# Kernel optimization log

Hardware: AMD Instinct MI355X
Metric: run time of the kernel (lower is better)

Reference implementation:

```python
"""Hybrid decoder trunk: DEPTH layers, each a single conditioned mixer sub-layer with parallel head groups.

Per layer (Hymba-style parallel head groups, sandwich norm, adaLN conditioning):
  shift, scale, gate = split(SiLU(c) @ W_mod + b_mod)
  h = RMSNorm_pre(x) * (1 + scale) + shift
  one combined input projection h @ W_in -> columns partitioned among three head groups:
    A: sliding-window (128) grouped-query softmax attention with rotary and learned per-head sinks
    B: multi-scale retention (RetNet), chunkwise-recurrent form, own rotation + per-head decay
    C: gated linear attention (GLA), chunked, low-rank data-dependent key-channel decay
  every branch output * SiLU(gate path of the same width); B and C are per-head RMS-normalised first
  y = concat(A, B, C) @ W_out
  x = x + gate * RMSNorm_post(y)

Inputs: x (BATCH, SEQ, D_MODEL) f32, c (BATCH, D_MODEL) f32, positions (BATCH, SEQ) int32,
per-layer parameters stacked on a leading DEPTH axis.
Output: (BATCH, SEQ, D_MODEL).
"""
import jax, jax.numpy as jnp
from jax import lax
import numpy as np

D_MODEL = 1024
BATCH = 8
SEQ = 2048
DEPTH = 2

HEAD_DIM = 64
ATTN_HEADS = 8
ATTN_KV_HEADS = 2
ATTN_GROUP = ATTN_HEADS // ATTN_KV_HEADS
WINDOW = 128
ATTN_BLOCK = 128
ROPE_THETA = 10000.0

RET_HEADS = 4
RET_DK = 64
RET_DV = 64
RET_CHUNK = 128

GLA_HEADS = 4
GLA_DK = 32
GLA_DV = 64
GLA_CHUNK = 64
GLA_GATE_RANK = 16
GLA_GATE_NORMALIZER = 16.0

EPS = 1e-6

ATTN_W = ATTN_HEADS * HEAD_DIM
RET_W = RET_HEADS * RET_DV
GLA_W = GLA_HEADS * GLA_DV
D_MIX = ATTN_W + RET_W + GLA_W

IN_SIZES = (
    ATTN_HEADS * HEAD_DIM, ATTN_KV_HEADS * HEAD_DIM, ATTN_KV_HEADS * HEAD_DIM, ATTN_W,
    RET_HEADS * RET_DK, RET_HEADS * RET_DK, RET_HEADS * RET_DV, RET_W,
    GLA_HEADS * GLA_DK, GLA_HEADS * GLA_DK, GLA_HEADS * GLA_DV, GLA_W,
    GLA_GATE_RANK,
)
D_IN = sum(IN_SIZES)
IN_SPLITS = [int(s) for s in np.cumsum(IN_SIZES)[:-1]]


def rms_norm(x, gain=None):
    xf = x.astype(jnp.float32)
    y = xf * lax.rsqrt(jnp.mean(xf * xf, axis=-1, keepdims=True) + EPS)
    if gain is not None:
        y = y * gain.astype(jnp.float32)
    return y.astype(x.dtype)


def apply_rotary(x, positions, inv_freq):
    ang = positions.astype(jnp.float32)[..., None] * inv_freq
    cos = jnp.cos(ang)[:, :, None, :]
    sin = jnp.sin(ang)[:, :, None, :]
    x1, x2 = jnp.split(x.astype(jnp.float32), 2, axis=-1)
    out = jnp.concatenate([x1 * cos - x2 * sin, x2 * cos + x1 * sin], axis=-1)
    return out.astype(x.dtype)


def sliding_window_attention(q, k, v, sinks):
    B, S, H, D = q.shape
    nb = S // ATTN_BLOCK
    qb = q.reshape(B, nb, ATTN_BLOCK, ATTN_KV_HEADS, ATTN_GROUP, D)
    kb = k.reshape(B, nb, ATTN_BLOCK, ATTN_KV_HEADS, D)
    vb = v.reshape(B, nb, ATTN_BLOCK, ATTN_KV_HEADS, D)

    def with_prev(t):
        prev = jnp.pad(t, ((0, 0), (1, 0), (0, 0), (0, 0), (0, 0)))[:, :-1]
        return jnp.concatenate([prev, t], axis=2)

    kk, vv = with_prev(kb), with_prev(vb)
    s = jnp.einsum('bnqhgd,bnkhd->bnhgqk', qb, kk).astype(jnp.float32) * (D ** -0.5)
    i = jnp.arange(ATTN_BLOCK)[:, None]
    j = jnp.arange(2 * ATTN_BLOCK)[None, :]
    rel = i + ATTN_BLOCK - j
    kpos = (jnp.arange(nb)[:, None] - 1) * ATTN_BLOCK + jnp.arange(2 * ATTN_BLOCK)[None, :]
    valid = ((rel >= 0) & (rel < WINDOW))[None] & (kpos >= 0)[:, None, :]
    s = jnp.where(valid[None, :, None, None], s, -1e30)
    sink = sinks.astype(jnp.float32).reshape(ATTN_KV_HEADS, ATTN_GROUP)[None, None, :, :, None, None]
    sink = jnp.broadcast_to(sink, s.shape[:-1] + (1,))
    p = jax.nn.softmax(jnp.concatenate([s, sink], axis=-1), axis=-1)[..., :-1]
    o = jnp.einsum('bnhgqk,bnkhd->bnqhgd', p.astype(v.dtype), vv)
    return o.reshape(B, S, H * D)


def retention(q, k, v):
    B, S, H, Dk = q.shape
    Dv = v.shape[-1]
    C = RET_CHUNK
    nc = S // C
    f32 = jnp.float32
    log_g = jnp.log(1.0 - 2.0 ** (-5.0 - jnp.arange(H, dtype=f32)))
    idx = jnp.arange(C, dtype=f32)
    diff = idx[:, None] - idx[None, :]
    dmask = jnp.where(diff >= 0, jnp.exp(log_g[:, None, None] * jnp.maximum(diff, 0.0)), 0.0)
    q_decay = jnp.exp(log_g[:, None] * (idx + 1.0))[..., None]
    k_decay = jnp.exp(log_g[:, None] * (C - 1.0 - idx))[..., None]
    chunk_decay = jnp.exp(log_g * C)[:, None, None]

    def to_chunks(t):
        return t.astype(f32).reshape(B, nc, C, H, t.shape[-1]).transpose(1, 0, 3, 2, 4)

    qc, kc, vc = to_chunks(q), to_chunks(k * (Dk ** -0.5)), to_chunks(v)

    def step(state, inp):
        qi, ki, vi = inp
        sc = jnp.einsum('bhid,bhjd->bhij', qi, ki) * dmask
        intra = jnp.einsum('bhij,bhjv->bhiv', sc, vi)
        inter = jnp.einsum('bhid,bhdv->bhiv', qi * q_decay, state)
        new_state = chunk_decay * state + jnp.einsum('bhjd,bhjv->bhdv', ki * k_decay, vi)
        return new_state, intra + inter

    state0 = jnp.zeros((B, H, Dk, Dv), f32)
    _, out = lax.scan(step, state0, (qc, kc, vc))
    return out.transpose(1, 0, 3, 2, 4).reshape(B, S, H, Dv).astype(v.dtype)


def gated_linear_attention(q, k, v, log_a):
    B, S, H, Dk = q.shape
    Dv = v.shape[-1]
    C = GLA_CHUNK
    nc = S // C
    f32 = jnp.float32

    def to_chunks(t):
        return t.astype(f32).reshape(B, nc, C, H, t.shape[-1]).transpose(1, 0, 3, 2, 4)

    qc, kc, vc, gc = to_chunks(q * (Dk ** -0.5)), to_chunks(k), to_chunks(v), to_chunks(log_a)
    causal = jnp.tril(jnp.ones((C, C), dtype=bool))[..., None]

    def step(state, inp):
        qi, ki, vi, gi = inp
        b = jnp.cumsum(gi, axis=2)
        rel = b[:, :, :, None, :] - b[:, :, None, :, :]
        decay = jnp.where(causal, jnp.exp(jnp.minimum(rel, 0.0)), 0.0)
        sc = jnp.einsum('bhid,bhijd,bhjd->bhij', qi, decay, ki)
        intra = jnp.einsum('bhij,bhjv->bhiv', sc, vi)
        inter = jnp.einsum('bhid,bhdv->bhiv', qi * jnp.exp(b), state)
        b_last = b[:, :, -1:, :]
        new_state = (jnp.exp(b_last)[:, :, 0, :, None] * state
                     + jnp.einsum('bhjd,bhjv->bhdv', ki * jnp.exp(b_last - b), vi))
        return new_state, intra + inter

    state0 = jnp.zeros((B, H, Dk, Dv), f32)
    _, out = lax.scan(step, state0, (qc, kc, vc, gc))
    return out.transpose(1, 0, 3, 2, 4).reshape(B, S, H, Dv).astype(v.dtype)


def hybrid_layer(x, c_act, positions, w_mod, b_mod, pre_gain, post_gain, w_in, sinks,
                 gla_gate_w, gla_gate_b, gla_norm_gain, w_out):
    B, S, _ = x.shape
    mod = c_act @ w_mod + b_mod
    shift, scale, gate = jnp.split(mod[:, None, :], 3, axis=-1)
    h = rms_norm(x, pre_gain) * (1.0 + scale) + shift
    proj = h @ w_in
    (aq, ak, av, ag, rq, rk, rv, rg, gq, gk, gv, gg, ga) = jnp.split(proj, IN_SPLITS, axis=-1)

    rope_freq = ROPE_THETA ** (-jnp.arange(0, HEAD_DIM, 2, dtype=jnp.float32) / HEAD_DIM)
    aq = apply_rotary(aq.reshape(B, S, ATTN_HEADS, HEAD_DIM), positions, rope_freq)
    ak = apply_rotary(ak.reshape(B, S, ATTN_KV_HEADS, HEAD_DIM), positions, rope_freq)
    av = av.reshape(B, S, ATTN_KV_HEADS, HEAD_DIM)
    a_out = sliding_window_attention(aq, ak, av, sinks) * jax.nn.silu(ag)

    ret_freq = 1.0 / (10000.0 ** jnp.linspace(0.0, 1.0, RET_DK // 2, dtype=jnp.float32))
    rq = apply_rotary(rq.reshape(B, S, RET_HEADS, RET_DK), positions, ret_freq)
    rk = apply_rotary(rk.reshape(B, S, RET_HEADS, RET_DK), positions, ret_freq)
    r = retention(rq, rk, rv.reshape(B, S, RET_HEADS, RET_DV))
    r_out = rms_norm(r).reshape(B, S, RET_W) * jax.nn.silu(rg)

    gate_logits = (ga @ gla_gate_w + gla_gate_b).astype(jnp.float32)
    log_a = (jax.nn.log_sigmoid(gate_logits) / GLA_GATE_NORMALIZER).reshape(B, S, GLA_HEADS, GLA_DK)
    g = gated_linear_attention(gq.reshape(B, S, GLA_HEADS, GLA_DK), gk.reshape(B, S, GLA_HEADS, GLA_DK),
                               gv.reshape(B, S, GLA_HEADS, GLA_DV), log_a)
    g_out = rms_norm(g, gla_norm_gain).reshape(B, S, GLA_W) * jax.nn.silu(gg)

    y = jnp.concatenate([a_out, r_out, g_out], axis=-1) @ w_out
    return x + gate * rms_norm(y, post_gain)


def setup_inputs(seed: int = 0) -> dict:
    key = jax.random.key(seed)
    ks = jax.random.split(key, 16)
    f32 = jnp.float32
    x = jax.random.normal(ks[0], (BATCH, SEQ, D_MODEL), f32)
    c = jax.random.normal(ks[1], (BATCH, D_MODEL), f32)
    positions = jnp.broadcast_to(jnp.arange(SEQ, dtype=jnp.int32)[None, :], (BATCH, SEQ))
    w_mod = jax.random.normal(ks[2], (DEPTH, D_MODEL, 3 * D_MODEL), f32) * (0.5 * D_MODEL ** -0.5)
    b_mod = jax.random.normal(ks[3], (DEPTH, 3 * D_MODEL), f32) * 0.01
    pre_norm_gain = 1.0 + 0.02 * jax.random.normal(ks[4], (DEPTH, D_MODEL), f32)
    post_norm_gain = 1.0 + 0.02 * jax.random.normal(ks[5], (DEPTH, D_MODEL), f32)
    w_in = jax.random.normal(ks[6], (DEPTH, D_MODEL, D_IN), f32) * (D_MODEL ** -0.5)
    attn_sinks = 0.5 * jax.random.normal(ks[7], (DEPTH, ATTN_HEADS), f32)
    gla_gate_w = jax.random.normal(ks[8], (DEPTH, GLA_GATE_RANK, GLA_HEADS * GLA_DK), f32) * (GLA_GATE_RANK ** -0.5)
    gla_gate_b = 0.01 * jax.random.normal(ks[9], (DEPTH, GLA_HEADS * GLA_DK), f32)
    gla_norm_gain = 1.0 + 0.02 * jax.random.normal(ks[10], (DEPTH, GLA_DV), f32)
    w_out = jax.random.normal(ks[11], (DEPTH, D_MIX, D_MODEL), f32) * (D_MIX ** -0.5)
    return {"x": x, "c": c, "positions": positions, "w_mod": w_mod, "b_mod": b_mod,
            "pre_norm_gain": pre_norm_gain, "post_norm_gain": post_norm_gain, "w_in": w_in,
            "attn_sinks": attn_sinks, "gla_gate_w": gla_gate_w, "gla_gate_b": gla_gate_b,
            "gla_norm_gain": gla_norm_gain, "w_out": w_out}


def reference(x, c, positions, w_mod, b_mod, pre_norm_gain, post_norm_gain, w_in,
              attn_sinks, gla_gate_w, gla_gate_b, gla_norm_gain, w_out):
    c_act = jax.nn.silu(c)
    for l in range(DEPTH):
        x = hybrid_layer(x, c_act, positions, w_mod[l], b_mod[l], pre_norm_gain[l], post_norm_gain[l],
                         w_in[l], attn_sinks[l], gla_gate_w[l], gla_gate_b[l], gla_norm_gain[l], w_out[l])
    return x
```

## Files before the change

kernel.hip:

```cpp
#include <hip/hip_runtime.h>
#include <hip/hip_cooperative_groups.h>
#include <cstdio>
#include <cstdint>
namespace cg = cooperative_groups;

constexpr int NB = 8, SEQ = 2048, DM = 1024, DEPTH = 2, MROWS = NB * SEQ;
constexpr int DIN = 3088, NMAIN = 3072;
constexpr int PBLD = 3136, HLD = 1088, MLD = 1088;
constexpr int AQ = 0, AK = 512, AV = 640, AG = 768, RQ = 1280, RK = 1536, RV = 1792, RG = 2048, GQ = 2304, GK = 2432, GV = 2560, GG = 2816, GA = 3072;
constexpr float EPS = 1e-6f;
#ifndef PROBE_DUP
#define PROBE_DUP 0
#endif
constexpr int NTHREADS = 512, LDS_BYTES = 147456;
#define LAS __attribute__((address_space(3)))
extern __shared__ __attribute__((aligned(16))) unsigned char g_lds[];
constexpr int TM_OFF = LDS_BYTES - 32;
__device__ __forceinline__ int vcu_index() { int v = ((volatile LAS int*)((LAS unsigned char*)g_lds + TM_OFF))[1]; v = __builtin_amdgcn_readfirstlane(v); asm volatile("" : "+s"(v)); return v; }
__device__ __forceinline__ int vcu_from_block() { const int g = gridDim.x, bx = blockIdx.x; return (g % 8 == 0) ? (bx % 8) * (g / 8) + bx / 8 : bx; }

constexpr size_t WS_BAR = 0;
constexpr size_t WS_MOD = WS_BAR + 32768;
constexpr size_t WS_HB = WS_MOD + 196608;
constexpr size_t WS_WTIN = WS_HB + (size_t)MROWS * HLD * 2;
constexpr size_t WS_PB = WS_WTIN + (size_t)DEPTH * NMAIN * DM * 2;
constexpr size_t WS_MIXB = WS_PB + (size_t)MROWS * PBLD * 2;
constexpr size_t WS_X1B = WS_MIXB + (size_t)MROWS * MLD * 2;
constexpr size_t WS_WFOUT = WS_X1B + (size_t)MROWS * DM * 2;
constexpr size_t WS_URET = WS_WFOUT + (size_t)DEPTH * DM * DM * 2;
constexpr size_t WS_UGLA = WS_URET + (size_t)512 * 4096 * 4;
constexpr size_t WS_SRET = WS_UGLA + (size_t)1024 * 2048 * 4;
constexpr size_t WS_SGLA = WS_SRET + (size_t)512 * 4096 * 2;
constexpr size_t WS_BCUM = WS_SGLA + (size_t)1024 * 2048 * 2;
constexpr size_t WS_WFG = WS_BCUM + (size_t)MROWS * 128 * 4;
constexpr size_t WS_DGLA = WS_WFG + (size_t)DEPTH * 4 * 64 * 1024;
constexpr size_t WS_TOTAL = WS_DGLA + (size_t)1024 * 32 * 4;
struct Params {
    const float* x; const float* c; const int* pos; const float* w_mod; const float* b_mod;
    const float* pre_g; const float* post_g; const float* w_in; const float* sinks;
    const float* gate_w; const float* gate_b; const float* gla_g; const float* w_out;
    float* out; unsigned char* ws;
    __device__ __forceinline__ unsigned* bar() const { return (unsigned*)(ws + WS_BAR); }
    __device__ __forceinline__ float* mod() const { return (float*)(ws + WS_MOD); }
    __device__ __forceinline__ unsigned short* hb() const { return (unsigned short*)(ws + WS_HB); }
    __device__ __forceinline__ unsigned short* wt_in() const { return (unsigned short*)(ws + WS_WTIN); }
    __device__ __forceinline__ unsigned short* pb() const { return (unsigned short*)(ws + WS_PB); }
    __device__ __forceinline__ unsigned short* mixb() const { return (unsigned short*)(ws + WS_MIXB); }
    __device__ __forceinline__ unsigned short* x1b() const { return (unsigned short*)(ws + WS_X1B); }
    __device__ __forceinline__ unsigned short* wf_out() const { return (unsigned short*)(ws + WS_WFOUT); }
    __device__ __forceinline__ float* uret() const { return (float*)(ws + WS_URET); }
    __device__ __forceinline__ float* ugla() const { return (float*)(ws + WS_UGLA); }
    __device__ __forceinline__ unsigned short* sret() const { return (unsigned short*)(ws + WS_SRET); }
    __device__ __forceinline__ unsigned short* sgla() const { return (unsigned short*)(ws + WS_SGLA); }
    __device__ __forceinline__ float* bcum() const { return (float*)(ws + WS_BCUM); }
    __device__ __forceinline__ unsigned short* wfg() const { return (unsigned short*)(ws + WS_WFG); }
    __device__ __forceinline__ float* dgla() const { return (float*)(ws + WS_DGLA); }
};

typedef float f32x2_t __attribute__((ext_vector_type(2)));
typedef __bf16 bf16x2_t __attribute__((ext_vector_type(2)));
__device__ __forceinline__ unsigned pk2(float lo, float hi) { const f32x2_t v = {lo, hi}; return __builtin_bit_cast(unsigned, __builtin_convertvector(v, bf16x2_t)); }
__device__ __forceinline__ unsigned short f2bf(float f) { return (unsigned short)(pk2(f, 0.f) & 0xffffu); }
__device__ __forceinline__ float bf2f(unsigned short h) { return __uint_as_float(((unsigned)h) << 16); }
template <int CTRL, int ROWMASK> __device__ __forceinline__ float dpp_mov0(float v) { return __builtin_bit_cast(float, __builtin_amdgcn_update_dpp(0, __builtin_bit_cast(int, v), CTRL, ROWMASK, 0xf, true)); }
__device__ __forceinline__ float wave_sum(float v) {
    v += dpp_mov0<0xB1, 0xf>(v);
    v += dpp_mov0<0x4E, 0xf>(v);
    v += dpp_mov0<0x141, 0xf>(v);
    v += dpp_mov0<0x140, 0xf>(v);
    v += dpp_mov0<0x142, 0xa>(v);
    v += dpp_mov0<0x143, 0xc>(v);
    return __builtin_bit_cast(float, __builtin_amdgcn_readlane(__builtin_bit_cast(int, v), 63));
}
__device__ __forceinline__ float wave_max(float v) {
#pragma unroll
    for (int o = 1; o < 64; o <<= 1) v = fmaxf(v, __shfl_xor(v, o));
    return v;
}
__device__ __forceinline__ float silu(float v) { return v / (1.f + expf(-v)); }
__device__ __forceinline__ int phys_col(int c) { const bool rot = (c < 640) || (c >= 1280 && c < 1792); const int d = c & 63; return rot ? (c & ~63) + ((d < 32) ? 2 * d : 2 * (d - 32) + 1) : c; }
__device__ __forceinline__ int log_col(int pc) { const bool rot = (pc < 640) || (pc >= 1280 && pc < 1792); const int o = pc & 63; return rot ? (pc & ~63) + ((o & 1) ? 32 + (o >> 1) : (o >> 1)) : pc; }


namespace pg8 {
#define PG8_LAS __attribute__((address_space(3)))
typedef unsigned short bf16_t;
typedef short bf16x8 __attribute__((ext_vector_type(8)));
typedef float f32x4 __attribute__((ext_vector_type(4)));
typedef unsigned u32x4 __attribute__((ext_vector_type(4)));
constexpr int BM = 256, BK = 64, HALF = 128, HTB = HALF * BK * 2  , STAGE_BYTES = 8 * HTB, NXCD = 8, WGM = 8;

__host__ __device__ __forceinline__ int lds_byte(int r, int c) { const int st = (r >> 4) * 2 + (c >> 5), rr = r & 15, cc = c & 31, ob = rr * 64 + cc * 2; return st * 1024 + (ob ^ (((ob >> 9) & 1) << 5)); }
__host__ __device__ __forceinline__ void stage_rc(int b, int& R, int& C) { const int st = b / 1024, sb = b % 1024, swz = sb ^ (((sb >> 9) & 1) << 5); R = (st >> 1) * 16 + swz / 64; C = (st & 1) * 32 + (swz % 64) / 2; }
__host__ __device__ __forceinline__ int perm32(int rho) { const int n = rho >> 4, i = rho & 15; return 8 * (i >> 2) + 4 * n + (i & 3); }

struct Unit { int pm, pn; };
struct Gemm { const bf16_t* A; const bf16_t* Bt; int M, N, K, lda; };

struct StaticOrder {
    int nM, nN, nwg, G, c;
    __host__ __device__ void init(int M, int N, int G_, int c_) { nM = M / BM; nN = N / BM; nwg = nM * nN; G = G_; c = c_; }
    __host__ __device__ bool next(int i, Unit& u) const {
        const long L = (long)i * G + c; if (L >= nwg) return false;
        int wgid = (int)L; { const int q = nwg / NXCD, r = nwg % NXCD, xcd = wgid % NXCD, off = wgid / NXCD; wgid = (xcd < r ? xcd * (q + 1) : r * (q + 1) + (xcd - r) * q) + off; }
        const int nig = WGM * nN, gid = wgid / nig, fm = gid * WGM, gsz = (nM - fm) < WGM ? (nM - fm) : WGM;
        u.pm = fm + ((wgid % nig) % gsz); u.pn = (wgid % nig) / gsz; return true;
    }
    __device__ __forceinline__ void a_ready(const Unit&) const {}
    __device__ __forceinline__ void done(const Unit&) const {}
};
__device__ __forceinline__ unsigned cvt_pk_bf16(float lo, float hi) { unsigned r; asm volatile("v_cvt_pk_bf16_f32 %0, %1, %2" : "=v"(r) : "v"(lo), "v"(hi)); return r; }

struct EpiProj {
    static constexpr bool PERM = true, AFTER_DRAIN = false;
    bf16_t* O; const PG8_LAS int* posl;
    __device__ __forceinline__ static int rtype_of(int seg) { return (seg <= 4) ? 0 : ((seg >= 10 && seg <= 13) ? 1 : -1); }
    __device__ __forceinline__ static float scale_of(int seg) { return (seg <= 3 || seg == 12 || seg == 13) ? 0.125f : (seg == 18 ? 0.17677669529663687f : 1.0f); }
    __device__ __forceinline__ void operator()(const f32x4 (&acc)[2][2][4][2], const Unit& u, int slot, int, int, int) const {
        int t_ = threadIdx.x; asm volatile("" : "+v"(t_));
        const int wid = t_ >> 6, lane = t_ & 63, wr = wid >> 2, wc = wid & 3, fr = lane & 15, fq = lane >> 4;
        const int rl0 = wr * 64 + fr, row0 = u.pm * BM + rl0, col0 = u.pn * BM + wc * 32 + 8 * fq;
        const int ibase = 16 * (wc & 1) + 4 * fq;
        const int rt0 = rtype_of(u.pn * 2), rt1 = rtype_of(u.pn * 2 + 1), rt = rt0 >= 0 ? rt0 : rt1;
        const float sc0 = scale_of(u.pn * 2), sc1 = scale_of(u.pn * 2 + 1);
        float fv[4];
#pragma unroll
        for (int q = 0; q < 4; ++q) fv[q] = __builtin_amdgcn_exp2f(-(float)(ibase + q) * (rt == 1 ? 13.287712379549449f / 31.f : 13.287712379549449f / 32.f)) * 0.15915494309189535f;
#pragma unroll
        for (int it = 0; it < 8; ++it) {
            const int ai = it >> 2, m = it & 3;
            const int row = row0 + ai * HALF + m * 16;
            float cs[4], sn[4];
            if (rt >= 0) {
                const float pos = (float)posl[slot * 256 + rl0 + ai * HALF + m * 16];
#pragma unroll
                for (int q = 0; q < 4; ++q) { const float rev = pos * fv[q], fx = rev - __builtin_floorf(rev); cs[q] = __builtin_amdgcn_cosf(fx); sn[q] = __builtin_amdgcn_sinf(fx); }
            }
#pragma unroll
            for (int bj = 0; bj < 2; ++bj) {
                const bool rot = (bj == 0 ? rt0 : rt1) >= 0; const float sc = bj == 0 ? sc0 : sc1;
                f32x4 v0 = acc[ai][bj][m][0], v1 = acc[ai][bj][m][1];
                if (rot) {
                    f32x4 r0, r1;
                    r0[0] = v0[0] * cs[0] - v0[1] * sn[0]; r0[1] = v0[1] * cs[0] + v0[0] * sn[0];
                    r0[2] = v0[2] * cs[1] - v0[3] * sn[1]; r0[3] = v0[3] * cs[1] + v0[2] * sn[1];
                    r1[0] = v1[0] * cs[2] - v1[1] * sn[2]; r1[1] = v1[1] * cs[2] + v1[0] * sn[2];
                    r1[2] = v1[2] * cs[3] - v1[3] * sn[3]; r1[3] = v1[3] * cs[3] + v1[2] * sn[3];
                    v0 = r0; v1 = r1;
                }
                v0 = v0 * sc; v1 = v1 * sc;
                u32x4 w; w.x = cvt_pk_bf16(v0[0], v0[1]); w.y = cvt_pk_bf16(v0[2], v0[3]); w.z = cvt_pk_bf16(v1[0], v1[1]); w.w = cvt_pk_bf16(v1[2], v1[3]);
                *(u32x4*)(O + (size_t)row * PBLD + col0 + bj * HALF) = w;
            }
        }
    }
};
template <class Epi, class Sched>
__device__ __forceinline__ void gemm_phase(PG8_LAS unsigned char* lds, const Gemm g, const Sched& S, const Epi& E) {
    int tid_l = threadIdx.x; asm volatile("" : "+v"(tid_l));
    const int tid = tid_l, wid = __builtin_amdgcn_readfirstlane(tid >> 6), lane = tid & 63, wr = wid >> 2, wc = wid & 3, fr = lane & 15, fq = lane >> 4;
    const int K = g.K, nt = K / BK;
    unsigned voffA[2], voffB[2];
#pragma unroll
    for (int i = 0; i < 2; ++i) { int R, C; stage_rc(tid * 16 + i * 8192, R, C); const int Rb = Epi::PERM ? ((R & ~31) + perm32(R & 31)) : R;
        voffA[i] = (unsigned)(R * g.lda + C) * 2u; voffB[i] = (unsigned)(Rb * K + C) * 2u; }
    const size_t kstep = (size_t)(BK * 2);
    const size_t hstepA = (size_t)HALF * g.lda * 2, hstepB = (size_t)HALF * K * 2;
    const size_t tstepA = 2 * hstepA, tstepB = 2 * hstepB;
    const unsigned ldsw = (unsigned)wid * 1024u;
    const int aoff = lds_byte(wr * 64 + fr, fq * 8), boff = lds_byte(wc * 32 + fr, fq * 8);
#define PG8_SA(b, h) (((b) * 2 + (h)) * HTB)
#define PG8_SB(b, h) ((4 + (b) * 2 + (h)) * HTB)
#define PG8_STAGE(bufoff, gbase, voff) do { _Pragma("unroll") for (int _i = 0; _i < 2; ++_i) \
        __builtin_amdgcn_global_load_lds((const unsigned*)((const char*)(gbase) + (voff)[_i]), (PG8_LAS unsigned*)(lds + (bufoff) + ldsw + _i * 8192), 16, 0, 0); } while (0)
#define PG8_LDA(dst, b, h) do { _Pragma("unroll") for (int m = 0; m < 4; ++m) _Pragma("unroll") for (int k = 0; k < 2; ++k) dst[m][k] = *(const PG8_LAS bf16x8*)(lds + PG8_SA(b, h) + aoff + m * 2048 + k * 1024); } while (0)
#define PG8_LDB(dst, b, h) do { _Pragma("unroll") for (int n = 0; n < 2; ++n) _Pragma("unroll") for (int k = 0; k < 2; ++k) dst[n][k] = *(const PG8_LAS bf16x8*)(lds + PG8_SB(b, h) + boff + n * 2048 + k * 1024); } while (0)
#define PG8_MMA(ai, bj, At, Bt) do { __builtin_amdgcn_s_setprio(1); _Pragma("unroll") for (int m = 0; m < 4; ++m) _Pragma("unroll") for (int n = 0; n < 2; ++n) _Pragma("unroll") for (int k = 0; k < 2; ++k) \
        acc[ai][bj][m][n] = __builtin_amdgcn_mfma_f32_16x16x32_bf16(Bt[n][k], At[m][k], acc[ai][bj][m][n], 0, 0, 0); __builtin_amdgcn_s_setprio(0); } while (0)
#define PG8_WAIT_V(n) asm volatile("s_waitcnt vmcnt(" #n ")" ::: "memory")
#define PG8_WAIT_L(n) asm volatile("s_waitcnt lgkmcnt(" #n ")" ::: "memory")
#define PG8_BAR __builtin_amdgcn_s_barrier()
#define PG8_SCHED __builtin_amdgcn_sched_barrier(0)
    Unit cur, nxt; int ui = 0;
    if (!S.next(0, cur)) return;
    f32x4 acc[2][2][4][2];
#pragma unroll
    for (int a = 0; a < 2; ++a)
#pragma unroll
        for (int b = 0; b < 2; ++b)
#pragma unroll
            for (int m = 0; m < 4; ++m)
#pragma unroll
                for (int n = 0; n < 2; ++n) acc[a][b][m][n] = (f32x4){0.f, 0.f, 0.f, 0.f};
    bf16x8 At[4][2], B0[2][2], B1[2][2];
    const char* cA = (const char*)g.A + (size_t)cur.pm * tstepA; const char* cB = (const char*)g.Bt + (size_t)cur.pn * tstepB;
    S.a_ready(cur);
    PG8_STAGE(PG8_SB(0, 0), cB, voffB); PG8_STAGE(PG8_SA(0, 0), cA, voffA); PG8_STAGE(PG8_SB(0, 1), cB + hstepB, voffB); PG8_STAGE(PG8_SA(0, 1), cA + hstepA, voffA);
    if (wr == 1) PG8_BAR;
    PG8_WAIT_V(4); PG8_BAR;
    PG8_STAGE(PG8_SB(1, 0), cB + kstep, voffB); PG8_STAGE(PG8_SA(1, 0), cA + kstep, voffA); PG8_STAGE(PG8_SB(1, 1), cB + hstepB + kstep, voffB);
    PG8_WAIT_V(6); PG8_BAR;
    for (;;) {
        const bool has_next = S.next(ui + 1, nxt);
        const char* nA = has_next ? (const char*)g.A + (size_t)nxt.pm * tstepA : cA; const char* nB = has_next ? (const char*)g.Bt + (size_t)nxt.pn * tstepB : cB;
        for (int t = 0; t < nt; t += 2) {
            const bool last = (t == nt - 2);
            const char* a1 = cA + (size_t)(t + 1) * kstep;
            const char* a2 = last ? nA : cA + (size_t)(t + 2) * kstep; const char* b2 = last ? nB : cB + (size_t)(t + 2) * kstep;
            const char* a3 = a2 + kstep; const char* b3 = b2 + kstep;
            if (last && has_next) S.a_ready(nxt);
            PG8_LDB(B0, 0, 0); PG8_SCHED; PG8_LDA(At, 0, 0); PG8_STAGE(PG8_SA(1, 1), a1 + hstepA, voffA);
            PG8_WAIT_L(8); PG8_BAR; PG8_WAIT_L(0); PG8_MMA(0, 0, At, B0); PG8_BAR; PG8_SCHED;
            PG8_LDB(B1, 0, 1); PG8_STAGE(PG8_SB(0, 0), b2, voffB);
            PG8_BAR; PG8_WAIT_L(0); PG8_MMA(0, 1, At, B1); PG8_BAR;
            PG8_LDA(At, 0, 1); PG8_STAGE(PG8_SA(0, 0), a2, voffA);
            PG8_BAR; PG8_WAIT_L(0); PG8_MMA(1, 0, At, B0); PG8_BAR; PG8_SCHED;
            PG8_STAGE(PG8_SB(0, 1), b2 + hstepB, voffB);
            PG8_WAIT_V(6); PG8_BAR; PG8_MMA(1, 1, At, B1); PG8_BAR;
            PG8_LDB(B0, 1, 0); PG8_SCHED; PG8_LDA(At, 1, 0); PG8_STAGE(PG8_SA(0, 1), a2 + hstepA, voffA);
            PG8_WAIT_L(8); PG8_BAR; PG8_WAIT_L(0); PG8_MMA(0, 0, At, B0); PG8_BAR; PG8_SCHED;
            PG8_LDB(B1, 1, 1); PG8_STAGE(PG8_SB(1, 0), b3, voffB);
            PG8_BAR; PG8_WAIT_L(0); PG8_MMA(0, 1, At, B1); PG8_BAR;
            PG8_LDA(At, 1, 1); PG8_STAGE(PG8_SA(1, 0), a3, voffA);
            PG8_BAR; PG8_WAIT_L(0); PG8_MMA(1, 0, At, B0); PG8_BAR; PG8_SCHED;
            PG8_STAGE(PG8_SB(1, 1), b3 + hstepB, voffB);
            PG8_WAIT_V(6); PG8_BAR; PG8_MMA(1, 1, At, B1); PG8_BAR;
        }
        if constexpr (!Epi::AFTER_DRAIN) { E(acc, cur, ui, wc, fr, fq); S.done(cur); }
        if (!has_next) break;
#pragma unroll
        for (int a = 0; a < 2; ++a)
#pragma unroll
            for (int b = 0; b < 2; ++b)
#pragma unroll
                for (int m = 0; m < 4; ++m)
#pragma unroll
                    for (int n = 0; n < 2; ++n) acc[a][b][m][n] = (f32x4){0.f, 0.f, 0.f, 0.f};
        cur = nxt; cA = nA; cB = nB; ++ui;
    }
    PG8_WAIT_V(0);
    if (wr == 0) PG8_BAR;
    PG8_BAR;
    if constexpr (Epi::AFTER_DRAIN) { E.fused(acc, cur, wr, wc, fr, fq, lds, wid, lane); S.done(cur); }
#undef PG8_SA
#undef PG8_SB
#undef PG8_STAGE
#undef PG8_LDA
#undef PG8_LDB
#undef PG8_MMA
#undef PG8_WAIT_V
#undef PG8_WAIT_L
#undef PG8_BAR
#undef PG8_SCHED
}
}

__device__ __forceinline__ void phase_mod(const int tid_, const int bid_, const Params& p, float* smem) {
    float* sc = smem;
    float* red = smem + NB * DM;
    for (int i = tid_; i < NB * DM; i += NTHREADS) sc[i] = silu(p.c[i]);
    __syncthreads();
    const int wave = __builtin_amdgcn_readfirstlane(tid_ >> 6), lane = tid_ & 63, cl = lane & 31, kh = lane >> 5;
    const __amdgpu_buffer_rsrc_t wrs = __builtin_amdgcn_make_buffer_rsrc((void*)p.w_mod, 0, DEPTH * DM * 3 * DM * 4, 0x00020000);
    for (int grp = bid_; grp < DEPTH * 3 * DM / 32; grp += gridDim.x) {
        const int l = grp / (3 * DM / 32), j = (grp % (3 * DM / 32)) * 32 + cl, k0 = wave * 128 + kh * 64;
        const int voff = (kh * 64 * 3 * DM + j) * 4, soff = (l * DM + wave * 128) * 3 * DM * 4;
        float acc[NB];
#pragma unroll
        for (int b = 0; b < NB; ++b) acc[b] = 0.f;
#pragma unroll 1
        for (int hq = 0; hq < 2; ++hq) {
            float wv[32];
#pragma unroll
            for (int k = 0; k < 32; ++k) wv[k] = __builtin_bit_cast(float, __builtin_amdgcn_raw_buffer_load_b32(wrs, voff, soff + (hq * 32 + k) * 3 * DM * 4, 0));
#pragma unroll
            for (int kc = 0; kc < 8; ++kc) {
#pragma unroll
                for (int b = 0; b < NB; ++b) {
                    const float4 s0 = *(const float4*)&sc[b * DM + k0 + hq * 32 + 4 * kc];
                    acc[b] += s0.x * wv[4 * kc + 0] + s0.y * wv[4 * kc + 1] + s0.z * wv[4 * kc + 2] + s0.w * wv[4 * kc + 3];
                }
                asm volatile("" ::: "memory");
            }
        }
#pragma unroll
        for (int b = 0; b < NB; ++b) { acc[b] += __shfl_xor(acc[b], 32); if (kh == 0) red[(wave * NB + b) * 32 + cl] = acc[b]; }
        __syncthreads();
        if (tid_ < 256) {
            const int b = tid_ >> 5, c2 = tid_ & 31, j2 = (grp % (3 * DM / 32)) * 32 + c2;
            float t = p.b_mod[l * 3 * DM + j2];
#pragma unroll
            for (int w8 = 0; w8 < 8; ++w8) t += red[(w8 * NB + b) * 32 + c2];
            p.mod()[(size_t)(l * NB + b) * 3 * DM + j2] = t;
        }
        __syncthreads();
    }
    __syncthreads();
}

struct NormRows { float4 v[8][4]; };
template <int RA, int RB> __device__ __forceinline__ void norm_issue(const int tid_, const float* xin, int blk, NormRows& R) {
    const int lane = tid_ & 63, wv = tid_ >> 6;
#pragma unroll
    for (int r = RA; r < RB; ++r)
#pragma unroll
        for (int i = 0; i < 4; ++i) R.v[r][i] = *(const float4*)(xin + (size_t)(blk * 64 + wv * 8 + r) * DM + (lane + 64 * i) * 4);
}
template <int RA, int RB> __device__ __forceinline__ void norm_finish(const int tid_, const Params& p, int l, int blk, const NormRows& R) {
    const int lane = tid_ & 63, wv = tid_ >> 6;
    const int b = (blk * 64) / SEQ;
    const float* shift = p.mod() + (size_t)(l * NB + b) * 3 * DM;
    const float* scale = shift + DM;
    const float* g = p.pre_g + l * DM;
    float4 mg[4], ms[4];
#pragma unroll
    for (int i = 0; i < 4; ++i) { const int k = (lane + 64 * i) * 4;
        const float4 gg = *(const float4*)(g + k), sc = *(const float4*)(scale + k); ms[i] = *(const float4*)(shift + k);
        mg[i] = make_float4(gg.x * (1.f + sc.x), gg.y * (1.f + sc.y), gg.z * (1.f + sc.z), gg.w * (1.f + sc.w)); }
#pragma unroll
    for (int r = RA; r < RB; ++r) {
        const size_t row = (size_t)(blk * 64 + wv * 8 + r);
        float ss = 0.f;
#pragma unroll
        for (int i = 0; i < 4; ++i) ss += R.v[r][i].x * R.v[r][i].x + R.v[r][i].y * R.v[r][i].y + R.v[r][i].z * R.v[r][i].z + R.v[r][i].w * R.v[r][i].w;
        ss = wave_sum(ss);
        const float rstd = rsqrtf(ss * (1.f / DM) + EPS);
#pragma unroll
        for (int i = 0; i < 4; ++i) {
            const int k = (lane + 64 * i) * 4;
            uint2 o;
            o.x = pk2(R.v[r][i].x * rstd * mg[i].x + ms[i].x, R.v[r][i].y * rstd * mg[i].y + ms[i].y);
            o.y = pk2(R.v[r][i].z * rstd * mg[i].z + ms[i].z, R.v[r][i].w * rstd * mg[i].w + ms[i].w);
            *(uint2*)(p.hb() + row * HLD + k) = o;
        }
    }
}

__device__ __forceinline__ void p0_transpose_item(const float* W, int K, int ldw, unsigned short* WT, int N, LAS float* scr, int item, int lane) {
    const int nblk = N / 32, kb = item / nblk, nb = item % nblk, k0 = 64 * kb, n0 = 32 * nb;
#pragma unroll
    for (int hb2 = 0; hb2 < 2; ++hb2) {
        float tv[16];
#pragma unroll
        for (int i = 0; i < 16; ++i) tv[i] = W[(size_t)(k0 + 2 * (16 * hb2 + i) + (lane >> 5)) * ldw + log_col(n0 + (lane & 31))];
#pragma unroll
        for (int i = 0; i < 16; ++i) scr[(2 * (16 * hb2 + i) + (lane >> 5)) * 33 + (lane & 31)] = tv[i];
        asm volatile("" ::: "memory");
    }
    asm volatile("s_waitcnt lgkmcnt(0)" ::: "memory");
    const int c = lane & 7;
#pragma unroll
    for (int j = 0; j < 4; ++j) { const int n = (lane >> 3) + 8 * j; const LAS float* s = scr + (8 * c) * 33 + n;
        uint4 o; o.x = pk2(s[0 * 33], s[1 * 33]); o.y = pk2(s[2 * 33], s[3 * 33]); o.z = pk2(s[4 * 33], s[5 * 33]); o.w = pk2(s[6 * 33], s[7 * 33]);
        *(uint4*)(WT + (size_t)(n0 + n) * K + k0 + 8 * c) = o; }
    asm volatile("s_waitcnt lgkmcnt(0)" ::: "memory");
}
__device__ __forceinline__ void phase_wprep(const int tid_, const int bid_, const Params& p, LAS unsigned char* lds) {
    const int wave = tid_ >> 6, lane = tid_ & 63;
    LAS float* scr = (LAS float*)(lds + wave * 16384);
    const int gw = bid_ * (NTHREADS / 64) + wave, ngw = gridDim.x * (NTHREADS / 64);
    constexpr int ITEMS = (DM / 64) * (NMAIN / 32);
    for (int it = gw; it < DEPTH * ITEMS; it += ngw) {
        const int l = it / ITEMS, r = it % ITEMS;
        p0_transpose_item(p.w_in + (size_t)l * DM * DIN, DM, DIN, p.wt_in() + (size_t)l * NMAIN * DM, NMAIN, scr, r, lane);
    }
}
__device__ __forceinline__ void phase_wprep_out(const int tid_, const int bid_, const Params& p) {
#pragma unroll 2
    for (int idx = bid_ * blockDim.x + tid_; idx < DEPTH * 32 * 64 * 64; idx += gridDim.x * blockDim.x) {
        const int l = idx / (32 * 64 * 64), r = idx % (32 * 64 * 64), ct = r / (64 * 64), s = (r / 64) % 64, lane = r % 64;
        const float* W = p.w_out + (size_t)l * DM * DM + (size_t)(16 * s + 8 * (lane >> 5)) * DM + 32 * ct + (lane & 31);
        uint4 o;
        o.x = pk2(W[0 * DM], W[1 * DM]); o.y = pk2(W[2 * DM], W[3 * DM]); o.z = pk2(W[4 * DM], W[5 * DM]); o.w = pk2(W[6 * DM], W[7 * DM]);
        *(uint4*)(p.wf_out() + (size_t)idx * 8) = o;
    }
}

__device__ __forceinline__ void phase_wprep_fold(const int tid_, const int bid_, const Params& p) {
    for (int idx = bid_ * blockDim.x + tid_; idx < DEPTH * 4 * 64 * 64; idx += gridDim.x * blockDim.x) {
        const int l = idx / (4 * 64 * 64), r = idx % (4 * 64 * 64), ct = r / (64 * 64), s = (r / 64) % 64, lane = r % 64;
        const int n = 32 * ct + (lane & 31), k0 = 16 * s + 8 * (lane >> 5);
        float gw[16];
#pragma unroll
        for (int q = 0; q < 16; ++q) gw[q] = p.gate_w[(l * 16 + q) * 128 + n];
        float v[8];
#pragma unroll
        for (int j = 0; j < 8; ++j) {
            const float4* wr = (const float4*)(p.w_in + (size_t)l * DM * DIN + (size_t)(k0 + j) * DIN + GA);
            float a = 0.f;
#pragma unroll
            for (int q = 0; q < 4; ++q) { const float4 t4 = wr[q]; a += t4.x * gw[4 * q] + t4.y * gw[4 * q + 1] + t4.z * gw[4 * q + 2] + t4.w * gw[4 * q + 3]; }
            v[j] = a;
        }
        uint4 o; o.x = pk2(v[0], v[1]); o.y = pk2(v[2], v[3]); o.z = pk2(v[4], v[5]); o.w = pk2(v[6], v[7]);
        *(uint4*)(p.wfg() + (size_t)idx * 8) = o;
    }
}

namespace op4 {
typedef short bf16x8 __attribute__((ext_vector_type(8)));
typedef float f32x16 __attribute__((ext_vector_type(16)));
constexpr int AROW = 2064;
typedef unsigned mixu32x2 __attribute__((ext_vector_type(2)));
static_assert(64 * AROW + 8192 <= LDS_BYTES - 16, "P4 LDS map");
__device__ __forceinline__ void outproj_phase(LAS unsigned char* lds, const Params& p, int l, const float* xin) {
    int tid0 = threadIdx.x; asm volatile("" : "+v"(tid0));
    const int wid = __builtin_amdgcn_readfirstlane(tid0 >> 6);
    const __amdgpu_buffer_rsrc_t brs = __builtin_amdgcn_make_buffer_rsrc((void*)(p.wf_out() + (size_t)l * DM * DM), 0, DM * DM * 2, 0x00020000);
    for (int unit = vcu_index(); unit < MROWS / 64; unit += gridDim.x) {
        const int row0 = unit * 64, b = row0 / SEQ;
        int lane = tid0 & 63; asm volatile("" : "+v"(lane));
        const int c = lane & 31, hh = lane >> 5;
        {
            const unsigned short* Ag = p.mixb() + (size_t)row0 * MLD + lane * 8;
#pragma unroll
            for (int i = 0; i < 16; ++i) { const int r = wid * 8 + (i >> 1), half = i & 1;
                __builtin_amdgcn_global_load_lds((const unsigned*)(Ag + (size_t)r * MLD + half * 512), (LAS unsigned*)(lds + r * AROW + half * 1024), 16, 0, 0); }
        }
        const int bvoff = lane * 16, bsoff = wid * 4 * 65536;
        const int rot = (((int)blockIdx.x >> 3) * 2 + ((int)blockIdx.x & 1)) & 63;
#define OP4_LDB(nt, s) __builtin_bit_cast(bf16x8, __builtin_amdgcn_raw_buffer_load_b128(brs, bvoff, bsoff + (nt) * 65536 + (s) * 1024, 0))
        f32x16 acc[2][4];
#pragma unroll
        for (int mt = 0; mt < 2; ++mt)
#pragma unroll
            for (int nt = 0; nt < 4; ++nt)
#pragma unroll
                for (int i = 0; i < 16; ++i) acc[mt][nt][i] = 0.f;
        bf16x8 Bq[4][4];
#pragma unroll
        for (int u = 0; u < 4; ++u)
#pragma unroll
            for (int nt = 0; nt < 4; ++nt) Bq[u][nt] = OP4_LDB(nt, (u + rot) & 63);
        asm volatile("s_waitcnt vmcnt(0)" ::: "memory");
        __syncthreads();
        const LAS unsigned char* a0p = lds + c * AROW + hh * 16;
        const LAS unsigned char* a1p = lds + (32 + c) * AROW + hh * 16;
        for (int s0 = 0; s0 < 64; s0 += 4) {
#pragma unroll
            for (int u = 0; u < 4; ++u) {
                const int s = (s0 + u + rot) & 63, sn = (((s0 + u + 4 < 64) ? s0 + u + 4 : 63) + rot) & 63;
                const bf16x8 a0 = *(const LAS bf16x8*)(a0p + s * 32);
                const bf16x8 a1 = *(const LAS bf16x8*)(a1p + s * 32);
#pragma unroll
                for (int nt = 0; nt < 4; ++nt) {
                    acc[0][nt] = __builtin_amdgcn_mfma_f32_32x32x16_bf16(a0, Bq[u][nt], acc[0][nt], 0, 0, 0);
                    acc[1][nt] = __builtin_amdgcn_mfma_f32_32x32x16_bf16(a1, Bq[u][nt], acc[1][nt], 0, 0, 0);
                }
                __builtin_amdgcn_sched_barrier(0);
#pragma unroll
                for (int nt = 0; nt < 4; ++nt) Bq[u][nt] = OP4_LDB(nt, sn);
                __builtin_amdgcn_sched_barrier(0);
            }
        }
        __syncthreads();
        int lane2 = tid0 & 63; asm volatile("" : "+v"(lane2));
        {
            const int c2 = lane2 & 31, hh2 = lane2 >> 5;
            LAS unsigned short* yw = (LAS unsigned short*)(lds + (4 * hh2) * AROW) + 128 * wid + c2;
#pragma unroll
            for (int mt = 0; mt < 2; ++mt)
#pragma unroll
                for (int nt = 0; nt < 4; ++nt)
#pragma unroll
                    for (int i = 0; i < 16; ++i) yw[(32 * mt + (i & 3) + 8 * (i >> 2)) * (AROW / 2) + 32 * nt] = f2bf(acc[mt][nt][i]);
        }
        float4 xa[8][4];
        if (l == 0) {
#pragma unroll
            for (int rr = 0; rr < 8; ++rr)
#pragma unroll
                for (int j = 0; j < 4; ++j) xa[rr][j] = *(const float4*)(xin + (size_t)(row0 + wid * 8 + rr) * DM + (lane2 + 64 * j) * 4);
        } else {
#pragma unroll
            for (int rr = 0; rr < 8; ++rr)
#pragma unroll
                for (int j = 0; j < 4; ++j) { const mixu32x2 w = *(const mixu32x2*)(p.x1b() + (size_t)(row0 + wid * 8 + rr) * DM + (lane2 + 64 * j) * 4);
                    xa[rr][j] = make_float4(__uint_as_float(w.x << 16), __uint_as_float(w.x & 0xffff0000u), __uint_as_float(w.y << 16), __uint_as_float(w.y & 0xffff0000u)); }
        }
        float4 v1[4];
        LAS pg8::f32x4* pv2 = (LAS pg8::f32x4*)(lds + 64 * AROW);
        LAS pg8::f32x4* pv3 = pv2 + 256;
        if (l + 1 < DEPTH && tid0 < 256) {
            const float* md2 = p.mod() + (size_t)((l + 1) * NB + b) * 3 * DM;
            const float4 gg = *(const float4*)(p.pre_g + (l + 1) * DM + tid0 * 4), sh = *(const float4*)(md2 + tid0 * 4), sc = *(const float4*)(md2 + DM + tid0 * 4);
            pv2[tid0] = (pg8::f32x4){gg.x * (1.f + sc.x), gg.y * (1.f + sc.y), gg.z * (1.f + sc.z), gg.w * (1.f + sc.w)};
            pv3[tid0] = (pg8::f32x4){sh.x, sh.y, sh.z, sh.w};
        }
        {
            const float* gate = p.mod() + (size_t)(l * NB + b) * 3 * DM + 2 * DM;
            const float* pgp = p.post_g + l * DM;
#pragma unroll
            for (int j = 0; j < 4; ++j) { const int k = (lane2 + 64 * j) * 4;
                const float4 pg = *(const float4*)(pgp + k), gt = *(const float4*)(gate + k);
                v1[j] = make_float4(pg.x * gt.x, pg.y * gt.y, pg.z * gt.z, pg.w * gt.w); }
        }
        __syncthreads();
#pragma unroll
        for (int rr = 0; rr < 8; ++rr) {
            const int lr = wid * 8 + rr; const size_t go = (size_t)(row0 + lr) * DM;
            const LAS mixu32x2* yr = (const LAS mixu32x2*)(lds + lr * AROW);
            float yv[4][4]; float ss = 0.f;
#pragma unroll
            for (int j = 0; j < 4; ++j) { const mixu32x2 w = yr[lane2 + 64 * j];
                yv[j][0] = __uint_as_float(w.x << 16); yv[j][1] = __uint_as_float(w.x & 0xffff0000u); yv[j][2] = __uint_as_float(w.y << 16); yv[j][3] = __uint_as_float(w.y & 0xffff0000u);
                ss += yv[j][0] * yv[j][0] + yv[j][1] * yv[j][1] + yv[j][2] * yv[j][2] + yv[j][3] * yv[j][3]; }
            ss = wave_sum(ss);
            const float rstd = rsqrtf(ss * (1.f / DM) + EPS);
            float ss2 = 0.f; float4 xn[4];
#pragma unroll
            for (int j = 0; j < 4; ++j) { const int k = (lane2 + 64 * j) * 4;
                xn[j].x = xa[rr][j].x + v1[j].x * (yv[j][0] * rstd); xn[j].y = xa[rr][j].y + v1[j].y * (yv[j][1] * rstd);
                xn[j].z = xa[rr][j].z + v1[j].z * (yv[j][2] * rstd); xn[j].w = xa[rr][j].w + v1[j].w * (yv[j][3] * rstd);
                if (l + 1 < DEPTH) { mixu32x2 w; w.x = pk2(xn[j].x, xn[j].y); w.y = pk2(xn[j].z, xn[j].w); *(mixu32x2*)(p.x1b() + go + k) = w; }
                else *(float4*)(p.out + go + k) = xn[j];
                ss2 += xn[j].x * xn[j].x + xn[j].y * xn[j].y + xn[j].z * xn[j].z + xn[j].w * xn[j].w; }
            if (l + 1 < DEPTH) {
                ss2 = wave_sum(ss2);
                const float rstd2 = rsqrtf(ss2 * (1.f / DM) + EPS);
#pragma unroll
                for (int j = 0; j < 4; ++j) { const int k = (lane2 + 64 * j) * 4;
                    const pg8::f32x4 g2 = pv2[lane2 + 64 * j], s3 = pv3[lane2 + 64 * j];
                    uint2 o;
                    o.x = pk2(xn[j].x * rstd2 * g2[0] + s3[0], xn[j].y * rstd2 * g2[1] + s3[1]);
                    o.y = pk2(xn[j].z * rstd2 * g2[2] + s3[2], xn[j].w * rstd2 * g2[3] + s3[3]);
                    *(uint2*)(p.hb() + (size_t)(row0 + lr) * HLD + k) = o; }
            }
        }
        __syncthreads();
    }
}
#undef OP4_LDB
}

namespace mix {
typedef short bf16x8 __attribute__((ext_vector_type(8)));
typedef short s16x4 __attribute__((ext_vector_type(4)));
typedef float f32x16 __attribute__((ext_vector_type(16)));
typedef unsigned u32x4 __attribute__((ext_vector_type(4)));
typedef unsigned u32x2 __attribute__((ext_vector_type(2)));
typedef float f32x4 __attribute__((ext_vector_type(4)));
#define MFMA32(a, b, c) __builtin_amdgcn_mfma_f32_32x32x16_bf16((a), (b), (c), 0, 0, 0)
__device__ __forceinline__ bf16x8 lds_frag(const LAS unsigned char* p) { return *(const LAS bf16x8*)p; }
__device__ __forceinline__ bf16x8 lds_frag_perm(const LAS unsigned char* p) { const s16x4 lo = *(const LAS s16x4*)p, hi = *(const LAS s16x4*)(p + 16); return __builtin_shufflevector(lo, hi, 0, 1, 2, 3, 4, 5, 6, 7); }
template <int S_> __device__ __forceinline__ bf16x8 pack8(const f32x16& x) {
    u32x4 w; w.x = pk2(x[8 * S_ + 0], x[8 * S_ + 1]); w.y = pk2(x[8 * S_ + 2], x[8 * S_ + 3]); w.z = pk2(x[8 * S_ + 4], x[8 * S_ + 5]); w.w = pk2(x[8 * S_ + 6], x[8 * S_ + 7]);
    return __builtin_bit_cast(bf16x8, w);
}
__device__ __forceinline__ float fsilu(float v) { return v * __builtin_amdgcn_rcpf(1.f + __expf(-v)); }

constexpr int A_KP = 144, A_VTP = 528, A_OP = 528;
constexpr int A_K = 0, A_VT = 256 * A_KP, A_O = A_VT + 64 * A_VTP, A_END = A_O + 128 * A_OP;
static_assert(A_END <= LDS_BYTES, "attention LDS map");
__device__ __forceinline__ void attn_phase(LAS unsigned char* lds, const Params& p, int l) {
    int tid = threadIdx.x; asm volatile("" : "+v"(tid));
    const int wid = __builtin_amdgcn_readfirstlane(tid >> 6), lane = tid & 63, c = lane & 31, hh = lane >> 5;
    for (int unit = vcu_index(); unit < NB * 2 * 16; unit += gridDim.x) {
        const int qb = unit & 15, kvh = (unit >> 4) & 1, b = unit >> 5;
        const size_t R0 = (size_t)b * SEQ + qb * 128;
        const int g = wid >> 1, rh = wid & 1, h = kvh * 4 + g;
        bf16x8 qfa[2][4];
#pragma unroll
        for (int rg = 0; rg < 2; ++rg) { const unsigned short* qsrc = p.pb() + (R0 + rh * 64 + rg * 32 + c) * PBLD + AQ + h * 64 + 8 * hh;
#pragma unroll
            for (int s = 0; s < 4; ++s) qfa[rg][s] = *(const bf16x8*)(qsrc + 16 * s); }
#pragma unroll
        for (int i = 0; i < 4; ++i) {
            const int id = tid + 512 * i, key = id >> 3, part = id & 7;
            long kr = (long)R0 - 128 + key; if (kr < (long)b * SEQ) kr = (long)b * SEQ;
            const unsigned short* srow = p.pb() + (size_t)kr * PBLD;
            const u32x4 kv = *(const u32x4*)(srow + AK + kvh * 64 + part * 8);
            const u32x4 vv = *(const u32x4*)(srow + AV + kvh * 64 + part * 8);
            *(LAS u32x4*)(lds + A_K + key * A_KP + part * 16) = kv;
            LAS unsigned short* vt = (LAS unsigned short*)(lds + A_VT + (part * 8) * A_VTP) + key;
            vt[0 * (A_VTP / 2)] = (unsigned short)(vv.x & 0xffffu); vt[1 * (A_VTP / 2)] = (unsigned short)(vv.x >> 16);
            vt[2 * (A_VTP / 2)] = (unsigned short)(vv.y & 0xffffu); vt[3 * (A_VTP / 2)] = (unsigned short)(vv.y >> 16);
            vt[4 * (A_VTP / 2)] = (unsigned short)(vv.z & 0xffffu); vt[5 * (A_VTP / 2)] = (unsigned short)(vv.z >> 16);
            vt[6 * (A_VTP / 2)] = (unsigned short)(vv.w & 0xffffu); vt[7 * (A_VTP / 2)] = (unsigned short)(vv.w >> 16);
        }
        __syncthreads();
        const float sink = p.sinks[l * 8 + h];
#pragma unroll
        for (int rg = 0; rg < 2; ++rg) {
            const int r0 = rh * 64 + rg * 32, m = r0 >> 5;
            bf16x8 qf[4];
#pragma unroll
            for (int s = 0; s < 4; ++s) qf[s] = qfa[rg][s];
            f32x16 st[5];
#pragma unroll
            for (int t = 0; t < 5; ++t) {
#pragma unroll
                for (int i = 0; i < 16; ++i) st[t][i] = 0.f;
#pragma unroll
                for (int s = 0; s < 4; ++s) st[t] = MFMA32(lds_frag(lds + A_K + ((m + t) * 32 + c) * A_KP + (16 * s + 8 * hh) * 2), qf[s], st[t]);
            }
            float mx = sink;
#pragma unroll
            for (int t = 0; t < 5; ++t) {
                const bool tile_ok = (qb > 0) || (m + t >= 4);
#pragma unroll
                for (int i = 0; i < 16; ++i) {
                    const int kl = (i & 3) + 8 * (i >> 2) + 4 * hh;
                    const bool valid = tile_ok && (t == 0 ? (kl > c) : (t == 4 ? (kl <= c) : true));
                    st[t][i] = valid ? st[t][i] : -1e30f;
                    mx = fmaxf(mx, st[t][i]);
                }
            }
            mx = fmaxf(mx, __shfl_xor(mx, 32));
            float sum = 0.f;
            const float mxl = mx * 1.4426950408889634f;
#pragma unroll
            for (int t = 0; t < 5; ++t)
#pragma unroll
                for (int i = 0; i < 16; ++i) { const float e = __builtin_amdgcn_exp2f(st[t][i] * 1.4426950408889634f - mxl); st[t][i] = e; sum += e; }
            sum += __shfl_xor(sum, 32);
            sum += __expf(sink - mx);
            const float inv = __builtin_amdgcn_rcpf(sum);
            f32x16 ot[2];
#pragma unroll
            for (int dt = 0; dt < 2; ++dt)
#pragma unroll
                for (int i = 0; i < 16; ++i) ot[dt][i] = 0.f;
#pragma unroll
            for (int t = 0; t < 5; ++t) {
                const bf16x8 p0 = pack8<0>(st[t]), p1 = pack8<1>(st[t]);
#pragma unroll
                for (int dt = 0; dt < 2; ++dt) {
                    const LAS unsigned char* vp = lds + A_VT + (32 * dt + c) * A_VTP + ((m + t) * 32 + 4 * hh) * 2;
                    ot[dt] = MFMA32(lds_frag_perm(vp), p0, ot[dt]);
                    ot[dt] = MFMA32(lds_frag_perm(vp + 32), p1, ot[dt]);
                }
            }
#pragma unroll
            for (int dt = 0; dt < 2; ++dt)
#pragma unroll
                for (int q4 = 0; q4 < 4; ++q4) {
                    u32x2 w; w.x = pk2(ot[dt][4 * q4 + 0] * inv, ot[dt][4 * q4 + 1] * inv); w.y = pk2(ot[dt][4 * q4 + 2] * inv, ot[dt][4 * q4 + 3] * inv);
                    *(LAS u32x2*)(lds + A_O + (r0 + c) * A_OP + (g * 64 + 32 * dt + 8 * q4 + 4 * hh) * 2) = w;
                }
        }
        u32x4 gate8[8];
#pragma unroll
        for (int i = 0; i < 8; ++i) { const int id = tid + 512 * i, row = id >> 5, part = id & 31;
            gate8[i] = *(const u32x4*)(p.pb() + (R0 + row) * PBLD + AG + kvh * 256 + part * 8); }
        __syncthreads();
#pragma unroll
        for (int i = 0; i < 8; ++i) {
            const int id = tid + 512 * i, row = id >> 5, part = id & 31;
            const u32x4 o8 = *(const LAS u32x4*)(lds + A_O + row * A_OP + part * 16);
            const u32x4 g8 = gate8[i];
            u32x4 r;
#pragma unroll
            for (int j = 0; j < 4; ++j) {
                const float o0 = __uint_as_float(o8[j] << 16), o1 = __uint_as_float(o8[j] & 0xffff0000u);
                const float g0 = __uint_as_float(g8[j] << 16), g1 = __uint_as_float(g8[j] & 0xffff0000u);
                r[j] = pk2(o0 * fsilu(g0), o1 * fsilu(g1));
            }
            *(u32x4*)(p.mixb() + (R0 + row) * MLD + kvh * 256 + part * 8) = r;
        }
        __syncthreads();
    }
}

constexpr int R_P128 = 272, R_P64 = 144;
constexpr int RU_VT = 0, RU_KT = 64 * R_P128, RU_GRP = 2 * 64 * R_P128;
static_assert(2 * RU_GRP <= LDS_BYTES, "ret U LDS map");
__device__ __forceinline__ void scatter8(LAS unsigned char* base, int pitch, int row0, int col, const u32x4 v) {
    LAS unsigned short* t = (LAS unsigned short*)(base + row0 * pitch) + col; const int ps = pitch / 2;
    t[0 * ps] = (unsigned short)(v.x & 0xffffu); t[1 * ps] = (unsigned short)(v.x >> 16); t[2 * ps] = (unsigned short)(v.y & 0xffffu); t[3 * ps] = (unsigned short)(v.y >> 16);
    t[4 * ps] = (unsigned short)(v.z & 0xffffu); t[5 * ps] = (unsigned short)(v.z >> 16); t[6 * ps] = (unsigned short)(v.w & 0xffffu); t[7 * ps] = (unsigned short)(v.w >> 16);
}
__device__ __forceinline__ u32x4 scale8(const u32x4 v, float f) {
    u32x4 r;
#pragma unroll
    for (int j = 0; j < 4; ++j) r[j] = pk2(__uint_as_float(v[j] << 16) * f, __uint_as_float(v[j] & 0xffff0000u) * f);
    return r;
}
__device__ __forceinline__ void ret_u_phase(LAS unsigned char* lds, const Params& p) {
    int tid = threadIdx.x; asm volatile("" : "+v"(tid));
    const int wid = __builtin_amdgcn_readfirstlane(tid >> 6), lane = tid & 63, c = lane & 31, hh = lane >> 5, grp = wid >> 2, wl = wid & 3, tg = tid & 255;
    for (int unit = vcu_index(); unit < 256; unit += gridDim.x) {
        const int hp = unit & 1, ch = (unit >> 1) & 15, b = unit >> 5, h = 2 * hp + grp;
        const size_t T0 = (size_t)b * SEQ + ch * 128;
        const float l2g = log2f(1.f - __builtin_amdgcn_exp2f(-5.f - (float)h));
        LAS unsigned char* G = lds + grp * RU_GRP;
#pragma unroll
        for (int i = 0; i < 4; ++i) {
            const int id = tg + 256 * i, j = id >> 3, part = id & 7;
            const unsigned short* srow = p.pb() + (T0 + j) * PBLD;
            const u32x4 kv = *(const u32x4*)(srow + RK + h * 64 + part * 8);
            const u32x4 vv = *(const u32x4*)(srow + RV + h * 64 + part * 8);
            scatter8(G + RU_KT, R_P128, part * 8, j, scale8(kv, __builtin_amdgcn_exp2f((float)(127 - j) * l2g)));
            scatter8(G + RU_VT, R_P128, part * 8, j, vv);
        }
        __syncthreads();
        const int vt = wl >> 1, dt = wl & 1;
        f32x16 acc;
#pragma unroll
        for (int i = 0; i < 16; ++i) acc[i] = 0.f;
#pragma unroll
        for (int s = 0; s < 8; ++s)
            acc = MFMA32(lds_frag(G + RU_VT + (32 * vt + c) * R_P128 + (16 * s + 8 * hh) * 2), lds_frag(G + RU_KT + (32 * dt + c) * R_P128 + (16 * s + 8 * hh) * 2), acc);
        float* ug = p.uret() + ((size_t)((b * 4 + h) * 16 + ch)) * 4096 + 32 * dt + c;
#pragma unroll
        for (int i = 0; i < 16; ++i) ug[(32 * vt + (i & 3) + 8 * (i >> 2) + 4 * hh) * 64] = acc[i];
        __syncthreads();
    }
}
constexpr int RO_K = 0, RO_VT = 128 * R_P64, RO_ST = RO_VT + 64 * R_P128, RO_OUT = RO_ST + 64 * R_P64, RO_GRP = RO_OUT + 128 * R_P64;
static_assert(2 * RO_GRP <= LDS_BYTES, "ret out LDS map");
__device__ __forceinline__ void ret_out_phase(LAS unsigned char* lds, const Params& p) {
    int tid = threadIdx.x; asm volatile("" : "+v"(tid));
    const int wid = __builtin_amdgcn_readfirstlane(tid >> 6), lane = tid & 63, c = lane & 31, hh = lane >> 5, grp = wid >> 2, it = wid & 3, tg = tid & 255;
    for (int unit = vcu_index(); unit < 256; unit += gridDim.x) {
        const int hp = unit & 1, ch = (unit >> 1) & 15, b = unit >> 5, h = 2 * hp + grp;
        const size_t T0 = (size_t)b * SEQ + ch * 128;
        const float gam = 1.f - __builtin_amdgcn_exp2f(-5.f - (float)h), l2g = log2f(gam);
        LAS unsigned char* G = lds + grp * RO_GRP;
        const int il = 32 * it + c;
        bf16x8 qf[4];
        { const unsigned short* qsrc = p.pb() + (T0 + il) * PBLD + RQ + h * 64 + 8 * hh;
#pragma unroll
          for (int s = 0; s < 4; ++s) qf[s] = *(const bf16x8*)(qsrc + 16 * s); }
#pragma unroll
        for (int i = 0; i < 4; ++i) {
            const int id = tg + 256 * i, j = id >> 3, part = id & 7;
            const unsigned short* srow = p.pb() + (T0 + j) * PBLD;
            const u32x4 kv = *(const u32x4*)(srow + RK + h * 64 + part * 8);
            const u32x4 vv = *(const u32x4*)(srow + RV + h * 64 + part * 8);
            *(LAS u32x4*)(G + RO_K + j * R_P64 + part * 16) = kv;
            scatter8(G + RO_VT, R_P128, part * 8, j, vv);
        }
#pragma unroll
        for (int i = 0; i < 2; ++i) { const int id = tg + 256 * i, v = id >> 3, part = id & 7;
            *(LAS u32x4*)(G + RO_ST + v * R_P64 + part * 16) = *(const u32x4*)(p.sret() + ((size_t)((b * 4 + h) * 16 + ch)) * 4096 + v * 64 + part * 8); }
        __syncthreads();
        f32x16 acc[2];
#pragma unroll
        for (int vt = 0; vt < 2; ++vt) {
#pragma unroll
            for (int i = 0; i < 16; ++i) acc[vt][i] = 0.f;
#pragma unroll
            for (int s = 0; s < 4; ++s) acc[vt] = MFMA32(lds_frag(G + RO_ST + (32 * vt + c) * R_P64 + (16 * s + 8 * hh) * 2), qf[s], acc[vt]);
        }
        const float gi = __builtin_amdgcn_exp2f((float)il * l2g);
#pragma unroll
        for (int vt = 0; vt < 2; ++vt)
#pragma unroll
            for (int i = 0; i < 16; ++i) acc[vt][i] *= gi;
#pragma unroll 1
        for (int jt = 0; jt <= it; ++jt) {
            f32x16 st;
#pragma unroll
            for (int i = 0; i < 16; ++i) st[i] = 0.f;
#pragma unroll
            for (int s = 0; s < 4; ++s) st = MFMA32(lds_frag(G + RO_K + (32 * jt + c) * R_P64 + (16 * s + 8 * hh) * 2), qf[s], st);
#pragma unroll
            for (int i = 0; i < 16; ++i) { const int jl = 32 * jt + (i & 3) + 8 * (i >> 2) + 4 * hh, dlt = il - jl;
                st[i] = dlt >= 0 ? st[i] * __builtin_amdgcn_exp2f((float)dlt * l2g) : 0.f; }
            const bf16x8 p0 = pack8<0>(st), p1 = pack8<1>(st);
#pragma unroll
            for (int vt = 0; vt < 2; ++vt) {
                const LAS unsigned char* vp = G + RO_VT + (32 * vt + c) * R_P128 + (32 * jt + 4 * hh) * 2;
                acc[vt] = MFMA32(lds_frag_perm(vp), p0, acc[vt]);
                acc[vt] = MFMA32(lds_frag_perm(vp + 32), p1, acc[vt]);
            }
        }
        float ss = 0.f;
#pragma unroll
        for (int vt = 0; vt < 2; ++vt)
#pragma unroll
            for (int i = 0; i < 16; ++i) ss += acc[vt][i] * acc[vt][i];
        ss += __shfl_xor(ss, 32);
        const float rstd = rsqrtf(ss * (1.f / 64.f) + EPS);
#pragma unroll
        for (int vt = 0; vt < 2; ++vt)
#pragma unroll
            for (int q4 = 0; q4 < 4; ++q4) {
                u32x2 w; w.x = pk2(acc[vt][4 * q4 + 0] * rstd, acc[vt][4 * q4 + 1] * rstd); w.y = pk2(acc[vt][4 * q4 + 2] * rstd, acc[vt][4 * q4 + 3] * rstd);
                *(LAS u32x2*)(G + RO_OUT + il * R_P64 + (32 * vt + 8 * q4 + 4 * hh) * 2) = w;
            }
        u32x4 gate4[4];
#pragma unroll
        for (int i = 0; i < 4; ++i) { const int id = tg + 256 * i, row = id >> 3, part = id & 7; gate4[i] = *(const u32x4*)(p.pb() + (T0 + row) * PBLD + RG + h * 64 + part * 8); }
        __syncthreads();
#pragma unroll
        for (int i = 0; i < 4; ++i) {
            const int id = tg + 256 * i, row = id >> 3, part = id & 7;
            const u32x4 o8 = *(const LAS u32x4*)(G + RO_OUT + row * R_P64 + part * 16);
            const u32x4 g8 = gate4[i];
            u32x4 r;
#pragma unroll
            for (int j = 0; j < 4; ++j) {
                const float o0 = __uint_as_float(o8[j] << 16), o1 = __uint_as_float(o8[j] & 0xffff0000u);
                const float g0 = __uint_as_float(g8[j] << 16), g1 = __uint_as_float(g8[j] & 0xffff0000u);
                r[j] = pk2(o0 * fsilu(g0), o1 * fsilu(g1));
            }
            *(u32x4*)(p.mixb() + (T0 + row) * MLD + 512 + h * 64 + part * 8) = r;
        }
        __syncthreads();
    }
}

constexpr int G_P32 = 80, G_P64 = 144, G_BP = 33;
constexpr int GU_BT = 0, GU_VT = 64 * G_BP * 4, GU_KT = GU_VT + 64 * G_P64, GU_HEAD = GU_KT + 32 * G_P64, GU_AROW = 2064;
constexpr int GU_XCH = 4 * GU_HEAD;
static_assert(64 * GU_AROW <= LDS_BYTES && GU_XCH + 32768 <= LDS_BYTES - 16, "gla logits LDS map");
static_assert(4 * GU_HEAD <= LDS_BYTES, "gla U LDS map");
__device__ __forceinline__ u32x4 scale8v(const u32x4 v, const float* f) {
    u32x4 r;
#pragma unroll
    for (int j = 0; j < 4; ++j) r[j] = pk2(__uint_as_float(v[j] << 16) * f[2 * j], __uint_as_float(v[j] & 0xffff0000u) * f[2 * j + 1]);
    return r;
}
__device__ __forceinline__ void gla_logits_job(LAS unsigned char* lds, const Params& p, int l) {
    int tid = threadIdx.x; asm volatile("" : "+v"(tid));
    const int wid = __builtin_amdgcn_readfirstlane(tid >> 6), lane = tid & 63, c = lane & 31, hh = lane >> 5, h = wid >> 1, vt = wid & 1, th = tid & 127;
    const __amdgpu_buffer_rsrc_t wrs = __builtin_amdgcn_make_buffer_rsrc((void*)(p.wfg() + (size_t)l * 4 * 64 * 512), 0, 4 * 64 * 1024, 0x00020000);
    for (int unit = vcu_index(); unit < 256; unit += gridDim.x) {
        const int ch = unit & 31, b = unit >> 5;
        const size_t T0 = (size_t)b * SEQ + ch * 64;
        LAS unsigned char* H = lds + h * GU_HEAD;
        LAS float* bt = (LAS float*)(H + GU_BT);
        {
            const int kh = wid >> 2, nt = wid & 3;
            {
                const unsigned short* Ag = p.hb() + T0 * HLD + lane * 8;
#pragma unroll
                for (int i = 0; i < 16; ++i) { const int r = wid * 8 + (i >> 1), half = i & 1;
                    __builtin_amdgcn_global_load_lds((const unsigned*)(Ag + (size_t)r * HLD + half * 512), (LAS unsigned*)(lds + r * GU_AROW + half * 1024), 16, 0, 0); }
            }
            const int bso = nt * 65536 + kh * 32768;
            bf16x8 rb[16];
#pragma unroll
            for (int u = 0; u < 16; ++u) rb[u] = __builtin_bit_cast(bf16x8, __builtin_amdgcn_raw_buffer_load_b128(wrs, lane * 16, bso + u * 1024, 0));
            asm volatile("s_waitcnt vmcnt(0)" ::: "memory");
            __syncthreads();
            const LAS unsigned char* apl = lds + c * GU_AROW + hh * 16 + kh * 1024;
            f32x16 lg0, lg1;
#pragma unroll
            for (int i = 0; i < 16; ++i) { lg0[i] = 0.f; lg1[i] = 0.f; }
            for (int s0 = 0; s0 < 32; s0 += 16) {
#pragma unroll
                for (int u = 0; u < 16; ++u) {
                    const int s = s0 + u, sn = (s + 16 < 32) ? s + 16 : 31;
                    lg0 = MFMA32(*(const LAS bf16x8*)(apl + s * 32), rb[u], lg0);
                    lg1 = MFMA32(*(const LAS bf16x8*)(apl + 32 * GU_AROW + s * 32), rb[u], lg1);
                    __builtin_amdgcn_sched_barrier(0);
                    rb[u] = __builtin_bit_cast(bf16x8, __builtin_amdgcn_raw_buffer_load_b128(wrs, lane * 16, bso + sn * 1024, 0));
                    __builtin_amdgcn_sched_barrier(0);
                }
            }
            __syncthreads();
            LAS float* xr = (LAS float*)(lds + GU_XCH) + (nt * 32) * 64 + lane;
            if (kh == 1) {
#pragma unroll
                for (int i = 0; i < 16; ++i) { xr[i * 64] = lg0[i]; xr[(16 + i) * 64] = lg1[i]; }
            }
            __syncthreads();
            if (kh == 0) {
                const float gb = p.gate_b[l * 128 + 32 * nt + c];
                LAS float* btn = (LAS float*)(lds + nt * GU_HEAD + GU_BT);
#pragma unroll
                for (int i = 0; i < 16; ++i) {
                    const float x0 = lg0[i] + xr[i * 64] + gb, x1 = lg1[i] + xr[(16 + i) * 64] + gb;
                    const int r = (i & 3) + 8 * (i >> 2) + 4 * hh;
                    btn[r * G_BP + c] = (fminf(x0, 0.f) - __logf(1.f + __expf(-fabsf(x0)))) * (1.f / 16.f);
                    btn[(32 + r) * G_BP + c] = (fminf(x1, 0.f) - __logf(1.f + __expf(-fabsf(x1)))) * (1.f / 16.f);
                }
            }
        }
        __syncthreads();
        {
            const int d = th & 31, seg = th >> 5;
            LAS float* tot = (LAS float*)(H + GU_VT);
            float v[16]; float a = 0.f;
#pragma unroll
            for (int i = 0; i < 16; ++i) v[i] = bt[(16 * seg + i) * G_BP + d];
#pragma unroll
            for (int i = 0; i < 16; ++i) { a += v[i]; v[i] = a; }
            tot[seg * 32 + d] = a;
            __syncthreads();
            float off = 0.f;
#pragma unroll
            for (int q = 0; q < 3; ++q) off += (q < seg) ? tot[q * 32 + d] : 0.f;
#pragma unroll
            for (int i = 0; i < 16; ++i) bt[(16 * seg + i) * G_BP + d] = v[i] + off;
        }
        __syncthreads();
        {
#pragma unroll
            for (int i = 0; i < 16; ++i) { const int id = tid + 512 * i, row = id >> 7, col = id & 127;
                p.bcum()[(T0 + row) * 128 + col] = ((const LAS float*)(lds + (col >> 5) * GU_HEAD + GU_BT))[row * G_BP + (col & 31)]; }
        }
        __syncthreads();
    }
}
__device__ __forceinline__ void gla_u_phase(LAS unsigned char* lds, const Params& p, int l) {
    int tid = threadIdx.x; asm volatile("" : "+v"(tid));
    const int wid = __builtin_amdgcn_readfirstlane(tid >> 6), lane = tid & 63, c = lane & 31, hh = lane >> 5, h = wid >> 1, vt = wid & 1, th = tid & 127;
    for (int unit = vcu_index(); unit < 256; unit += gridDim.x) {
        const int ch = unit & 31, b = unit >> 5;
        const size_t T0 = (size_t)b * SEQ + ch * 64;
        LAS unsigned char* H = lds + h * GU_HEAD;
        LAS float* bt = (LAS float*)(H + GU_BT);
#pragma unroll
        for (int i = 0; i < 4; ++i) { const int id = th + 128 * i, row = id >> 3, part = id & 7;
            const f32x4 bv = *(const f32x4*)(p.bcum() + (T0 + row) * 128 + h * 32 + part * 4);
            bt[row * G_BP + part * 4 + 0] = bv[0]; bt[row * G_BP + part * 4 + 1] = bv[1]; bt[row * G_BP + part * 4 + 2] = bv[2]; bt[row * G_BP + part * 4 + 3] = bv[3]; }
        __syncthreads();
#pragma unroll
        for (int i = 0; i < 4; ++i) { const int id = th + 128 * i, j = id >> 3, part = id & 7;
            const u32x4 vv = *(const u32x4*)(p.pb() + (T0 + j) * PBLD + GV + h * 64 + part * 8);
            scatter8(H + GU_VT, G_P64, part * 8, j, vv); }
#pragma unroll
        for (int i = 0; i < 2; ++i) { const int id = th + 128 * i, j = id >> 2, part = id & 3;
            const u32x4 kv = *(const u32x4*)(p.pb() + (T0 + j) * PBLD + GK + h * 32 + part * 8);
            float f[8];
#pragma unroll
            for (int e = 0; e < 8; ++e) f[e] = __expf(-bt[j * G_BP + part * 8 + e]);
            scatter8(H + GU_KT, G_P64, part * 8, j, scale8v(kv, f)); }
        __syncthreads();
        f32x16 acc;
#pragma unroll
        for (int i = 0; i < 16; ++i) acc[i] = 0.f;
#pragma unroll
        for (int s = 0; s < 4; ++s)
            acc = MFMA32(lds_frag(H + GU_VT + (32 * vt + c) * G_P64 + (16 * s + 8 * hh) * 2), lds_frag(H + GU_KT + c * G_P64 + (16 * s + 8 * hh) * 2), acc);
        const float dl = __expf(bt[63 * G_BP + c]);
        const size_t ui = (size_t)((b * 4 + h) * 32 + ch);
        float* ug = p.ugla() + ui * 2048 + c;
#pragma unroll
        for (int i = 0; i < 16; ++i) ug[(32 * vt + (i & 3) + 8 * (i >> 2) + 4 * hh) * 32] = acc[i] * dl;
        if (vt == 0 && hh == 0) p.dgla()[ui * 32 + c] = dl;
        __syncthreads();
    }
}
constexpr int GO_BT = 0, GO_KS = 64 * G_BP * 4, GO_VT = GO_KS + 64 * G_P32, GO_ST = GO_VT + 64 * G_P64, GO_HEAD = GO_ST + 64 * G_P32;
static_assert(4 * GO_HEAD <= LDS_BYTES, "gla out LDS map");
__device__ __forceinline__ void gla_out_phase(LAS unsigned char* lds, const Params& p, int l) {
    int tid = threadIdx.x; asm volatile("" : "+v"(tid));
    const int wid = __builtin_amdgcn_readfirstlane(tid >> 6), lane = tid & 63, c = lane & 31, hh = lane >> 5, h = wid >> 1, it = wid & 1, th = tid & 127;
    for (int unit = vcu_index(); unit < 256; unit += gridDim.x) {
        const int ch = unit & 31, b = unit >> 5;
        const size_t T0 = (size_t)b * SEQ + ch * 64;
        LAS unsigned char* H = lds + h * GO_HEAD;
        LAS float* bt = (LAS float*)(H + GO_BT);
        const int il = 32 * it + c;
        u32x4 qraw[2];
#pragma unroll
        for (int s = 0; s < 2; ++s) qraw[s] = *(const u32x4*)(p.pb() + (T0 + il) * PBLD + GQ + h * 32 + 16 * s + 8 * hh);
#pragma unroll
        for (int i = 0; i < 4; ++i) { const int id = th + 128 * i, row = id >> 3, part = id & 7;
            const f32x4 bv = *(const f32x4*)(p.bcum() + (T0 + row) * 128 + h * 32 + part * 4);
            bt[row * G_BP + part * 4 + 0] = bv[0]; bt[row * G_BP + part * 4 + 1] = bv[1]; bt[row * G_BP + part * 4 + 2] = bv[2]; bt[row * G_BP + part * 4 + 3] = bv[3]; }
#pragma unroll
        for (int i = 0; i < 2; ++i) { const int id = th + 128 * i, v = id >> 2, part = id & 3;
            *(LAS u32x4*)(H + GO_ST + v * G_P32 + part * 16) = *(const u32x4*)(p.sgla() + ((size_t)((b * 4 + h) * 32 + ch)) * 2048 + v * 32 + part * 8); }
        __syncthreads();
#pragma unroll
        for (int i = 0; i < 4; ++i) { const int id = th + 128 * i, j = id >> 3, part = id & 7;
            const u32x4 vv = *(const u32x4*)(p.pb() + (T0 + j) * PBLD + GV + h * 64 + part * 8);
            scatter8(H + GO_VT, G_P64, part * 8, j, vv); }
#pragma unroll
        for (int i = 0; i < 2; ++i) { const int id = th + 128 * i, j = id >> 2, part = id & 3;
            const u32x4 kv = *(const u32x4*)(p.pb() + (T0 + j) * PBLD + GK + h * 32 + part * 8);
            float f[8];
#pragma unroll
            for (int e = 0; e < 8; ++e) f[e] = __expf(-bt[j * G_BP + part * 8 + e]);
            *(LAS u32x4*)(H + GO_KS + j * G_P32 + part * 16) = scale8v(kv, f); }
        bf16x8 qf[2];
#pragma unroll
        for (int s = 0; s < 2; ++s) {
            const u32x4 qv = qraw[s];
            float f[8];
#pragma unroll
            for (int e = 0; e < 8; ++e) f[e] = __expf(bt[il * G_BP + 16 * s + 8 * hh + e]);
            qf[s] = __builtin_bit_cast(bf16x8, scale8v(qv, f));
        }
        __syncthreads();
        f32x16 acc[2];
#pragma unroll
        for (int vt = 0; vt < 2; ++vt) {
#pragma unroll
            for (int i = 0; i < 16; ++i) acc[vt][i] = 0.f;
#pragma unroll
            for (int s = 0; s < 2; ++s) acc[vt] = MFMA32(lds_frag(H + GO_ST + (32 * vt + c) * G_P32 + (16 * s + 8 * hh) * 2), qf[s], acc[vt]);
        }
#pragma unroll 1
        for (int jt = 0; jt <= it; ++jt) {
            f32x16 st;
#pragma unroll
            for (int i = 0; i < 16; ++i) st[i] = 0.f;
#pragma unroll
            for (int s = 0; s < 2; ++s) st = MFMA32(lds_frag(H + GO_KS + (32 * jt + c) * G_P32 + (16 * s + 8 * hh) * 2), qf[s], st);
#pragma unroll
            for (int i = 0; i < 16; ++i) { const int jl = 32 * jt + (i & 3) + 8 * (i >> 2) + 4 * hh; st[i] = (jl <= il) ? st[i] : 0.f; }
            const bf16x8 p0 = pack8<0>(st), p1 = pack8<1>(st);
#pragma unroll
            for (int vt = 0; vt < 2; ++vt) {
                const LAS unsigned char* vp = H + GO_VT + (32 * vt + c) * G_P64 + (32 * jt + 4 * hh) * 2;
                acc[vt] = MFMA32(lds_frag_perm(vp), p0, acc[vt]);
                acc[vt] = MFMA32(lds_frag_perm(vp + 32), p1, acc[vt]);
            }
        }
        float ss = 0.f;
#pragma unroll
        for (int vt = 0; vt < 2; ++vt)
#pragma unroll
            for (int i = 0; i < 16; ++i) ss += acc[vt][i] * acc[vt][i];
        ss += __shfl_xor(ss, 32);
        const float rstd = rsqrtf(ss * (1.f / 64.f) + EPS);
        __syncthreads();
#pragma unroll
        for (int vt = 0; vt < 2; ++vt)
#pragma unroll
            for (int q4 = 0; q4 < 4; ++q4) {
                u32x2 w; w.x = pk2(acc[vt][4 * q4 + 0] * rstd, acc[vt][4 * q4 + 1] * rstd); w.y = pk2(acc[vt][4 * q4 + 2] * rstd, acc[vt][4 * q4 + 3] * rstd);
                *(LAS u32x2*)(H + GO_VT + il * G_P64 + (32 * vt + 8 * q4 + 4 * hh) * 2) = w;
            }
        u32x4 gate4[4];
#pragma unroll
        for (int i = 0; i < 4; ++i) { const int id = th + 128 * i, row = id >> 3, part = id & 7; gate4[i] = *(const u32x4*)(p.pb() + (T0 + row) * PBLD + GG + h * 64 + part * 8); }
        __syncthreads();
#pragma unroll
        for (int i = 0; i < 4; ++i) {
            const int id = th + 128 * i, row = id >> 3, part = id & 7;
            const u32x4 o8 = *(const LAS u32x4*)(H + GO_VT + row * G_P64 + part * 16);
            const u32x4 g8 = gate4[i];
            const float* gn = p.gla_g + l * 64 + part * 8;
            u32x4 r;
#pragma unroll
            for (int j = 0; j < 4; ++j) {
                const float o0 = __uint_as_float(o8[j] << 16), o1 = __uint_as_float(o8[j] & 0xffff0000u);
                const float g0 = __uint_as_float(g8[j] << 16), g1 = __uint_as_float(g8[j] & 0xffff0000u);
                r[j] = pk2(o0 * gn[2 * j] * fsilu(g0), o1 * gn[2 * j + 1] * fsilu(g1));
            }
            *(u32x4*)(p.mixb() + (T0 + row) * MLD + 768 + h * 64 + part * 8) = r;
        }
        __syncthreads();
    }
}

__device__ __forceinline__ void scan_phase(const Params& p) {
    int tid = threadIdx.x; asm volatile("" : "+v"(tid));
    for (int w = vcu_index(); w < 256; w += gridDim.x) {
        const int bh = w >> 3, part = w & 7;
        {
            const int e = part * 512 + tid;
            const float gam = 1.f - __builtin_amdgcn_exp2f(-5.f - (float)(bh & 3)), g128 = __builtin_amdgcn_exp2f(128.f * log2f(gam));
            const float* u = p.uret() + (size_t)(bh * 16) * 4096 + e;
            unsigned short* s = p.sret() + (size_t)(bh * 16) * 4096 + e;
            float U[15];
#pragma unroll
            for (int c = 0; c < 15; ++c) U[c] = u[(size_t)c * 4096];
            float S = 0.f; s[0] = 0;
#pragma unroll
            for (int c = 0; c < 15; ++c) { S = g128 * S + U[c]; s[(size_t)(c + 1) * 4096] = f2bf(S * gam); }
        }
        if (tid < 256) {
            const int e = part * 256 + tid, d = e & 31;
            const float* u = p.ugla() + (size_t)(bh * 32) * 2048 + e;
            const float* dd = p.dgla() + (size_t)(bh * 32) * 32 + d;
            unsigned short* s = p.sgla() + (size_t)(bh * 32) * 2048 + e;
            float U[31], D[31];
#pragma unroll
            for (int c = 0; c < 31; ++c) { U[c] = u[(size_t)c * 2048]; D[c] = dd[c * 32]; }
            float S = 0.f; s[0] = 0;
#pragma unroll
            for (int c = 0; c < 31; ++c) { S = D[c] * S + U[c]; s[(size_t)(c + 1) * 2048] = f2bf(S); }
        }
    }
}
}

#define XB_TMO      128
#define XB_XCNT(j)  (256  + 64 * (j))
#define XB_XSUB(j)  (1280 + 64 * (j))
#define XB_XGEN(j)  (2304 + 64 * (j))
#define XB_TOP      3328
#define XB_TOPGEN   3392
#define XCD_BAR_WORDS 3456
#define XB_SPIN_CAP (1u << 18)

__device__ __forceinline__ unsigned xb_ld(unsigned* p)              { return __hip_atomic_load(p, __ATOMIC_RELAXED, __HIP_MEMORY_SCOPE_AGENT); }
__device__ __forceinline__ unsigned xb_add(unsigned* p, unsigned v) { return __hip_atomic_fetch_add(p, v, __ATOMIC_RELAXED, __HIP_MEMORY_SCOPE_AGENT); }
__device__ __forceinline__ unsigned xb_xcc_id() { return (unsigned)__builtin_amdgcn_s_getreg((3 << 11) | 20) & 0xFu; }
#define XB_SPIN(cond, bar) do { unsigned _sp = 0; while (cond) { __builtin_amdgcn_s_sleep(1); \
    if ((++_sp & 255u) == 0u) { if (xb_ld(&(bar)[XB_TMO])) break; if (_sp > XB_SPIN_CAP) { atomicAdd(&(bar)[XB_TMO], 1u); break; } } } } while (0)

struct XcdBarrier {
    unsigned* bar; unsigned x;
    volatile LAS unsigned* st;
};

__device__ __forceinline__ XcdBarrier xcd_barrier_post(unsigned* bar, volatile LAS unsigned* st) {
    XcdBarrier b; b.bar = bar; b.x = xb_xcc_id(); b.st = st;
    if (threadIdx.x == 0) ((volatile LAS unsigned*)((LAS unsigned char*)g_lds + TM_OFF))[2] = xb_add(&bar[XB_XCNT(b.x)], 1u);
    return b;
}
__device__ __forceinline__ void xcd_barrier_complete(unsigned* bar, unsigned x, unsigned& nloc, unsigned& nx) {
    const unsigned G = gridDim.x * gridDim.y * gridDim.z;
    unsigned sum, cnt, mine, sp = 0u;
    for (;;) {
        sum = 0u; cnt = 0u; mine = 0u;
#pragma unroll
        for (unsigned j = 0; j < 16; ++j) { const unsigned c = xb_ld(&bar[XB_XCNT(j)]); sum += c; cnt += (c > 0u) ? 1u : 0u; mine = (j == x) ? c : mine; }
        if (sum == G) break;
        __builtin_amdgcn_s_sleep(1);
        if ((++sp & 255u) == 0u) { if (xb_ld(&bar[XB_TMO])) break; if (sp > XB_SPIN_CAP) { atomicAdd(&bar[XB_TMO], 1u); break; } }
    }
    nloc = mine > 0u ? mine : 1u; nx = cnt > 0u ? cnt : 1u;
}

__device__ __forceinline__ void xcd_barrier(const XcdBarrier& b) {
    asm volatile("s_waitcnt vmcnt(0)" ::: "memory");
    __syncthreads();
    if (threadIdx.x == 0) {
        unsigned* bar = b.bar;
        __builtin_amdgcn_s_waitcnt(0);
        unsigned nloc = b.st[0], nx = b.st[1];
        if (nloc == 0u) { xcd_barrier_complete(bar, b.x, nloc, nx); b.st[0] = nloc; b.st[1] = nx; }
        const unsigned old = xb_add(&bar[XB_XSUB(b.x)], 1u);
        const unsigned gen = old / nloc;
        if (old + 1u == (gen + 1u) * nloc) {
            __builtin_amdgcn_fence(__ATOMIC_RELEASE, "agent");
            asm volatile("s_waitcnt vmcnt(0)" ::: "memory");
            const unsigned og = xb_add(&bar[XB_TOP], 1u);
            const unsigned tg = og / nx;
            if (og + 1u == (tg + 1u) * nx) xb_add(&bar[XB_TOPGEN], 1u);
            else XB_SPIN(xb_ld(&bar[XB_TOPGEN]) == tg, bar);
            __builtin_amdgcn_fence(__ATOMIC_ACQUIRE, "agent");
            xb_add(&bar[XB_XGEN(b.x)], 1u);
            asm volatile("s_waitcnt vmcnt(0)" ::: "memory");
        } else {
            __builtin_amdgcn_fence(__ATOMIC_ACQUIRE, "agent");
            XB_SPIN(xb_ld(&bar[XB_XGEN(b.x)]) == gen, bar);
            asm volatile("s_waitcnt vmcnt(0)" ::: "memory");
        }
    }
    __syncthreads();
}


#define XB_TSUB(j)  (3456 + 64 * (j))
#define XB_TGEN(j)  (4480 + 64 * (j))
__device__ __forceinline__ void team_setup(const XcdBarrier& b) {
    volatile LAS unsigned* tm = (volatile LAS unsigned*)((LAS unsigned char*)g_lds + TM_OFF);
    if (threadIdx.x == 0) {
        unsigned ok = (gridDim.x == 256u) ? 1u : 0u, npop = 0u, before = 0u;
#pragma unroll
        for (unsigned j = 0; j < 16; ++j) { const unsigned c = xb_ld(&b.bar[XB_XCNT(j)]); if (c != 0u) { ++npop; if (c != 32u) ok = 0u; if (j < b.x) ++before; } }
        if (npop != 8u) ok = 0u;
        tm[0] = ok;
        if (ok) tm[1] = before * 32u + tm[2];
    }
    __syncthreads();
}
__device__ __forceinline__ void team_barrier(const XcdBarrier& b) {
    asm volatile("s_waitcnt vmcnt(0)" ::: "memory");
    __syncthreads();
    if (threadIdx.x == 0) {
        volatile LAS unsigned* tm = (volatile LAS unsigned*)((LAS unsigned char*)g_lds + TM_OFF);
        __builtin_amdgcn_s_waitcnt(0);
        const unsigned r = tm[3]; tm[3] = r + 1u;
        (void)xb_add(&b.bar[XB_TSUB(b.x)], 1u);
        __builtin_amdgcn_fence(__ATOMIC_ACQUIRE, "agent");
        XB_SPIN(xb_ld(&b.bar[XB_TSUB(b.x)]) < (r + 1u) * 32u, b.bar);
        asm volatile("s_waitcnt vmcnt(0)" ::: "memory");
    }
    __syncthreads();
}
__device__ __forceinline__ void seam_barrier(const XcdBarrier& b) {
    const unsigned tmode = __builtin_amdgcn_readfirstlane(((volatile LAS unsigned*)((LAS unsigned char*)g_lds + TM_OFF))[0]);
    if (tmode) team_barrier(b); else xcd_barrier(b);
}

#define LAUNDER() int tid_ = threadIdx.x, bid_ = blockIdx.x; asm volatile("" : "+v"(tid_)); asm volatile("" : "+s"(bid_))
__global__ void __launch_bounds__(NTHREADS, 2) fwd_mega(Params p) {
    extern __shared__ __attribute__((aligned(16))) unsigned char lds_raw[];
    float* smem = (float*)lds_raw;
    LAS unsigned char* lds = (LAS unsigned char*)lds_raw;
    volatile LAS unsigned* bst = (volatile LAS unsigned*)(lds + LDS_BYTES - 16);
    if (threadIdx.x < 4) { bst[threadIdx.x] = 0u; ((volatile LAS unsigned*)((LAS unsigned char*)g_lds + TM_OFF))[threadIdx.x] = (threadIdx.x == 1) ? (unsigned)vcu_from_block() : 0u; }
    __syncthreads();
    const XcdBarrier gbar = xcd_barrier_post(p.bar(), bst);
#define DUPN(k) (1 + ((PROBE_DUP >> (k)) & 1))
    {
        LAUNDER();
        const int blk0 = vcu_index();
        NormRows R; norm_issue<0, 4>(tid_, p.x, blk0 < MROWS / 64 ? blk0 : 0, R);
        asm volatile("" ::: "memory");
        phase_wprep(tid_, bid_, p, lds); phase_wprep_out(tid_, bid_, p); phase_wprep_fold(tid_, bid_, p);
        __syncthreads();
        phase_mod(tid_, bid_, p, smem);
        asm volatile("" ::: "memory");
        xcd_barrier(gbar);
        team_setup(gbar);
        if (blk0 < MROWS / 64) { norm_issue<4, 8>(tid_, p.x, blk0, R); norm_finish<0, 8>(tid_, p, 0, blk0, R); }
    }
    for (int blk = vcu_index() + gridDim.x; blk < MROWS / 64; blk += gridDim.x) {
        LAUNDER();
        NormRows R; norm_issue<0, 8>(tid_, p.x, blk, R);
        norm_finish<0, 8>(tid_, p, 0, blk, R);
    }
    xcd_barrier(gbar);
    for (int l = 0; l < DEPTH; ++l) {
        const float* xin = l == 0 ? p.x : p.out;
        const bool job_first = (vcu_index() & 1) != 0;
        if (job_first) mix::gla_logits_job(lds, p, l);
        for (int r_ = 0; r_ < DUPN(1); ++r_) {
            pg8::Gemm g{p.hb(), p.wt_in() + (size_t)l * NMAIN * DM, MROWS, NMAIN, DM, HLD};
            pg8::StaticOrder S; S.init(MROWS, NMAIN, gridDim.x, (gridDim.x == 256) ? (vcu_index() & 31) * 8 + (vcu_index() >> 5) : (int)blockIdx.x);
            LAS int* posl = (LAS int*)(lds + pg8::STAGE_BYTES);
            for (int i = threadIdx.x; i < 4 * 256; i += NTHREADS) { pg8::Unit uu; if (S.next(i >> 8, uu)) posl[i] = p.pos[uu.pm * 256 + (i & 255)]; }
            __syncthreads();
            pg8::EpiProj E{p.pb(), posl};
            pg8::gemm_phase<pg8::EpiProj, pg8::StaticOrder>(lds, g, S, E);
        }
        if (!job_first) mix::gla_logits_job(lds, p, l);
        seam_barrier(gbar);
        for (int r_ = 0; r_ < DUPN(7); ++r_) mix::ret_u_phase(lds, p);
        for (int r_ = 0; r_ < DUPN(8); ++r_) mix::gla_u_phase(lds, p, l);
        seam_barrier(gbar);
        for (int r_ = 0; r_ < DUPN(5); ++r_) mix::scan_phase(p);
        for (int r_ = 0; r_ < DUPN(2); ++r_) mix::attn_phase(lds, p, l);
        seam_barrier(gbar);
        for (int r_ = 0; r_ < DUPN(3); ++r_) mix::ret_out_phase(lds, p);
        for (int r_ = 0; r_ < DUPN(9); ++r_) mix::gla_out_phase(lds, p, l);
        seam_barrier(gbar);
        for (int r_ = 0; r_ < ((l == 0) ? DUPN(4) : 1); ++r_) op4::outproj_phase(lds, p, l, xin);
        if (l + 1 < DEPTH) seam_barrier(gbar);
    }
}

extern "C" void kernel_launch(void* const* d_in, const int* in_sizes, int n_in, void* d_out, int out_size, void* d_ws, size_t ws_size, hipStream_t stream) {
    static int grid_blocks = 0;
    if (!grid_blocks) {
        int dev = 0, cus = 0, per_cu = 0;
        (void)hipGetDevice(&dev);
        (void)hipDeviceGetAttribute(&cus, hipDeviceAttributeMultiprocessorCount, dev);
        if (hipFuncSetAttribute((const void*)fwd_mega, hipFuncAttributeMaxDynamicSharedMemorySize, LDS_BYTES) != hipSuccess) fprintf(stderr, "kernel_launch: hipFuncSetAttribute failed\n");
        (void)hipOccupancyMaxActiveBlocksPerMultiprocessor(&per_cu, fwd_mega, NTHREADS, LDS_BYTES);
        if (per_cu < 1) fprintf(stderr, "kernel_launch: occupancy query says %d\n", per_cu);
        grid_blocks = cus;
    }
    Params p{};
    p.x = (const float*)d_in[0]; p.c = (const float*)d_in[1]; p.pos = (const int*)d_in[2]; p.w_mod = (const float*)d_in[3]; p.b_mod = (const float*)d_in[4];
    p.pre_g = (const float*)d_in[5]; p.post_g = (const float*)d_in[6]; p.w_in = (const float*)d_in[7]; p.sinks = (const float*)d_in[8];
    p.gate_w = (const float*)d_in[9]; p.gate_b = (const float*)d_in[10]; p.gla_g = (const float*)d_in[11]; p.w_out = (const float*)d_in[12];
    p.out = (float*)d_out;
    p.ws = (unsigned char*)d_ws;
    if (WS_TOTAL > ws_size) { fprintf(stderr, "kernel_launch: workspace too small: need %zu have %zu\n", (size_t)WS_TOTAL, ws_size); return; }
    if (hipMemsetAsync((unsigned char*)d_ws + WS_BAR, 0, 32768, stream) != hipSuccess) { fprintf(stderr, "kernel_launch: memset of the barrier words failed\n"); return; }
    void* args[] = {&p};
    hipError_t e = hipLaunchCooperativeKernel((void*)fwd_mega, dim3(grid_blocks), dim3(NTHREADS), args, LDS_BYTES, stream);
    if (e != hipSuccess) fprintf(stderr, "cooperative launch failed: %s (grid %d)\n", hipGetErrorString(e), grid_blocks);
}
```

Baseline: 519.3 us.

## Overlap phase seams with prefetch, LDS tile reuse and restructured barriers

Bundles many changes into the persistent megakernel. The projection GEMM tail can stage the next job's hb rows into LDS, and the GLA output and norm tiles are kept in LDS so the out-projection loads only part of each row from global memory. The team barrier spin now uses a generation counter. Weight regions and mix rows are touched before seams to warm cache, positions are staged once per layer, and the weight transpose is double-issued. The out-projection epilogue moves into a templated helper with coefficients preloaded. Together these aim to cut seam stalls and redundant global traffic, at the cost of more LDS coupling between phases and more complex synchronisation.

```diff
diff --git a/kernel.hip b/kernel.hip
--- a/kernel.hip
+++ b/kernel.hip
@@ -155,8 +155,21 @@
         }
     }
 };
-template <class Epi, class Sched>
-__device__ __forceinline__ void gemm_phase(PG8_LAS unsigned char* lds, const Gemm g, const Sched& S, const Epi& E) {
+struct JobPrefetch {
+    PG8_LAS unsigned char* lds; const unsigned short* rows; bool on;
+    __device__ __forceinline__ bool ready(int) const { return on; }
+    __device__ __forceinline__ void operator()() const {
+        int t = threadIdx.x; asm volatile("" : "+v"(t));
+        const int wid = __builtin_amdgcn_readfirstlane(t >> 6), lane = t & 63;
+        const unsigned short* Ag = rows + lane * 8;
+#pragma unroll
+        for (int i = 0; i < 16; ++i) { const int r = wid * 8 + (i >> 1), half = i & 1;
+            __builtin_amdgcn_global_load_lds((const unsigned*)(Ag + (size_t)r * HLD + half * 512), (PG8_LAS unsigned*)(lds + r * 2064 + half * 1024), 16, 0, 0); }
+    }
+};
+struct NoPost { __device__ __forceinline__ bool ready(int) const { return false; } __device__ __forceinline__ void operator()() const {} };
+template <class Epi, class Sched, class Post>
+__device__ __forceinline__ void gemm_phase(PG8_LAS unsigned char* lds, const Gemm g, const Sched& S, const Epi& E, const Post& post) {
     int tid_l = threadIdx.x; asm volatile("" : "+v"(tid_l));
     const int tid = tid_l, wid = __builtin_amdgcn_readfirstlane(tid >> 6), lane = tid & 63, wr = wid >> 2, wc = wid & 3, fr = lane & 15, fq = lane >> 4;
     const int K = g.K, nt = K / BK;
@@ -181,7 +194,7 @@
 #define PG8_WAIT_L(n) asm volatile("s_waitcnt lgkmcnt(" #n ")" ::: "memory")
 #define PG8_BAR __builtin_amdgcn_s_barrier()
 #define PG8_SCHED __builtin_amdgcn_sched_barrier(0)
-    Unit cur, nxt; int ui = 0;
+    Unit cur, nxt; int ui = 0; bool drained = false;
     if (!S.next(0, cur)) return;
     f32x4 acc[2][2][4][2];
 #pragma unroll
@@ -226,7 +239,14 @@
             PG8_STAGE(PG8_SB(1, 1), b3 + hstepB, voffB);
             PG8_WAIT_V(6); PG8_BAR; PG8_MMA(1, 1, At, B1); PG8_BAR;
         }
-        if constexpr (!Epi::AFTER_DRAIN) { E(acc, cur, ui, wc, fr, fq); S.done(cur); }
+        if constexpr (!Epi::AFTER_DRAIN) {
+            if (!has_next && post.ready(ui)) {
+                PG8_WAIT_V(0); if (wr == 0) PG8_BAR; PG8_BAR;
+                drained = true;
+                post();
+            }
+            E(acc, cur, ui, wc, fr, fq); S.done(cur);
+        }
         if (!has_next) break;
 #pragma unroll
         for (int a = 0; a < 2; ++a)
@@ -238,9 +258,11 @@
                     for (int n = 0; n < 2; ++n) acc[a][b][m][n] = (f32x4){0.f, 0.f, 0.f, 0.f};
         cur = nxt; cA = nA; cB = nB; ++ui;
     }
-    PG8_WAIT_V(0);
-    if (wr == 0) PG8_BAR;
-    PG8_BAR;
+    if (!drained) {
+        PG8_WAIT_V(0);
+        if (wr == 0) PG8_BAR;
+        PG8_BAR;
+    }
     if constexpr (Epi::AFTER_DRAIN) { E.fused(acc, cur, wr, wc, fr, fq, lds, wid, lane); S.done(cur); }
 #undef PG8_SA
 #undef PG8_SB
@@ -306,16 +328,21 @@
 #pragma unroll
         for (int i = 0; i < 4; ++i) R.v[r][i] = *(const float4*)(xin + (size_t)(blk * 64 + wv * 8 + r) * DM + (lane + 64 * i) * 4);
 }
-template <int RA, int RB> __device__ __forceinline__ void norm_finish(const int tid_, const Params& p, int l, int blk, const NormRows& R) {
-    const int lane = tid_ & 63, wv = tid_ >> 6;
+struct NormCoef { float4 gg[4], sc[4], sh[4]; };
+__device__ __forceinline__ void norm_coef(const int tid_, const Params& p, int l, int blk, NormCoef& C) {
+    const int lane = tid_ & 63;
     const int b = (blk * 64) / SEQ;
     const float* shift = p.mod() + (size_t)(l * NB + b) * 3 * DM;
     const float* scale = shift + DM;
     const float* g = p.pre_g + l * DM;
+#pragma unroll
+    for (int i = 0; i < 4; ++i) { const int k = (lane + 64 * i) * 4; C.gg[i] = *(const float4*)(g + k); C.sc[i] = *(const float4*)(scale + k); C.sh[i] = *(const float4*)(shift + k); }
+}
+template <int RA, int RB> __device__ __forceinline__ void norm_finish(const int tid_, const Params& p, int l, int blk, const NormRows& R, const NormCoef& C, LAS unsigned char* ltile, const bool to_lds) {
+    const int lane = tid_ & 63, wv = tid_ >> 6;
     float4 mg[4], ms[4];
 #pragma unroll
-    for (int i = 0; i < 4; ++i) { const int k = (lane + 64 * i) * 4;
-        const float4 gg = *(const float4*)(g + k), sc = *(const float4*)(scale + k); ms[i] = *(const float4*)(shift + k);
+    for (int i = 0; i < 4; ++i) { const float4 gg = C.gg[i], sc = C.sc[i]; ms[i] = C.sh[i];
         mg[i] = make_float4(gg.x * (1.f + sc.x), gg.y * (1.f + sc.y), gg.z * (1.f + sc.z), gg.w * (1.f + sc.w)); }
 #pragma unroll
     for (int r = RA; r < RB; ++r) {
@@ -332,21 +359,22 @@
             o.x = pk2(R.v[r][i].x * rstd * mg[i].x + ms[i].x, R.v[r][i].y * rstd * mg[i].y + ms[i].y);
             o.y = pk2(R.v[r][i].z * rstd * mg[i].z + ms[i].z, R.v[r][i].w * rstd * mg[i].w + ms[i].w);
             *(uint2*)(p.hb() + row * HLD + k) = o;
-        }
-    }
-}
-
-__device__ __forceinline__ void p0_transpose_item(const float* W, int K, int ldw, unsigned short* WT, int N, LAS float* scr, int item, int lane) {
+            if (to_lds) { typedef unsigned nf_u32x2 __attribute__((ext_vector_type(2))); *(LAS nf_u32x2*)(ltile + (wv * 8 + r) * 2064 + k * 2) = (nf_u32x2){o.x, o.y}; }
+        }
+        __builtin_amdgcn_sched_barrier(0);
+    }
+}
+
+__device__ __forceinline__ void p0_item_load(const float* W, int ldw, int N, int item, int lane, float (&tv)[32]) {
+    const int nblk = N / 32, kb = item / nblk, nb = item % nblk;
+    const float* src = W + (size_t)(64 * kb + (lane >> 5)) * ldw + log_col(32 * nb + (lane & 31));
+#pragma unroll
+    for (int i = 0; i < 32; ++i) tv[i] = src[(size_t)(2 * i) * ldw];
+}
+__device__ __forceinline__ void p0_item_store(int K, unsigned short* WT, int N, LAS float* scr, int item, int lane, const float (&tv)[32]) {
     const int nblk = N / 32, kb = item / nblk, nb = item % nblk, k0 = 64 * kb, n0 = 32 * nb;
 #pragma unroll
-    for (int hb2 = 0; hb2 < 2; ++hb2) {
-        float tv[16];
-#pragma unroll
-        for (int i = 0; i < 16; ++i) tv[i] = W[(size_t)(k0 + 2 * (16 * hb2 + i) + (lane >> 5)) * ldw + log_col(n0 + (lane & 31))];
-#pragma unroll
-        for (int i = 0; i < 16; ++i) scr[(2 * (16 * hb2 + i) + (lane >> 5)) * 33 + (lane & 31)] = tv[i];
-        asm volatile("" ::: "memory");
-    }
+    for (int i = 0; i < 32; ++i) scr[(2 * i + (lane >> 5)) * 33 + (lane & 31)] = tv[i];
     asm volatile("s_waitcnt lgkmcnt(0)" ::: "memory");
     const int c = lane & 7;
 #pragma unroll
@@ -360,9 +388,14 @@
     LAS float* scr = (LAS float*)(lds + wave * 16384);
     const int gw = bid_ * (NTHREADS / 64) + wave, ngw = gridDim.x * (NTHREADS / 64);
     constexpr int ITEMS = (DM / 64) * (NMAIN / 32);
-    for (int it = gw; it < DEPTH * ITEMS; it += ngw) {
-        const int l = it / ITEMS, r = it % ITEMS;
-        p0_transpose_item(p.w_in + (size_t)l * DM * DIN, DM, DIN, p.wt_in() + (size_t)l * NMAIN * DM, NMAIN, scr, r, lane);
+#pragma unroll 1
+    for (int it = gw; it < DEPTH * ITEMS; it += 2 * ngw) {
+        const int it2 = it + ngw;
+        float ta[32], tb[32];
+        p0_item_load(p.w_in + (size_t)(it / ITEMS) * DM * DIN, DIN, NMAIN, it % ITEMS, lane, ta);
+        if (it2 < DEPTH * ITEMS) p0_item_load(p.w_in + (size_t)(it2 / ITEMS) * DM * DIN, DIN, NMAIN, it2 % ITEMS, lane, tb);
+        p0_item_store(DM, p.wt_in() + (size_t)(it / ITEMS) * NMAIN * DM, NMAIN, scr, it % ITEMS, lane, ta);
+        if (it2 < DEPTH * ITEMS) p0_item_store(DM, p.wt_in() + (size_t)(it2 / ITEMS) * NMAIN * DM, NMAIN, scr, it2 % ITEMS, lane, tb);
     }
 }
 __device__ __forceinline__ void phase_wprep_out(const int tid_, const int bid_, const Params& p) {
@@ -403,19 +436,92 @@
 constexpr int AROW = 2064;
 typedef unsigned mixu32x2 __attribute__((ext_vector_type(2)));
 static_assert(64 * AROW + 8192 <= LDS_BYTES - 16, "P4 LDS map");
+static_assert(DEPTH == 2, "epi_rows<L0>: layer 0 reads the f32 input and feeds layer 1; layer 1 reads layer 0's bf16 copy and writes the output");
+template <bool L0> __device__ __forceinline__ void epi_rows(LAS unsigned char* lds, const Params& p, int l, int row0, int wid, int tid0, int lane2, const float* xin,
+                                                            const float4& sm_gg, const float4& sm_sh, const float4& sm_sc, const float4 (&sm_pg)[4], const float4 (&sm_gt)[4]) {
+    float4 xa[L0 ? 8 : 1][4]; mixu32x2 xw[L0 ? 1 : 8][4];
+    if constexpr (L0) {
+#pragma unroll
+        for (int rr = 0; rr < 8; ++rr)
+#pragma unroll
+            for (int j = 0; j < 4; ++j) xa[rr][j] = *(const float4*)(xin + (size_t)(row0 + wid * 8 + rr) * DM + (lane2 + 64 * j) * 4);
+    } else {
+#pragma unroll
+        for (int rr = 0; rr < 8; ++rr)
+#pragma unroll
+            for (int j = 0; j < 4; ++j) xw[rr][j] = *(const mixu32x2*)(p.x1b() + (size_t)(row0 + wid * 8 + rr) * DM + (lane2 + 64 * j) * 4);
+    }
+    float4 v1[4];
+    LAS pg8::f32x4* pv2 = (LAS pg8::f32x4*)(lds + 64 * AROW);
+    LAS pg8::f32x4* pv3 = pv2 + 256;
+    if (L0 && tid0 < 256) {
+        const float4 gg = sm_gg, sh = sm_sh, sc = sm_sc;
+        pv2[tid0] = (pg8::f32x4){gg.x * (1.f + sc.x), gg.y * (1.f + sc.y), gg.z * (1.f + sc.z), gg.w * (1.f + sc.w)};
+        pv3[tid0] = (pg8::f32x4){sh.x, sh.y, sh.z, sh.w};
+    }
+#pragma unroll
+    for (int j = 0; j < 4; ++j) { const float4 pg = sm_pg[j], gt = sm_gt[j]; v1[j] = make_float4(pg.x * gt.x, pg.y * gt.y, pg.z * gt.z, pg.w * gt.w); }
+    __syncthreads();
+#pragma unroll
+    for (int rr = 0; rr < 8; ++rr) {
+        const int lr = wid * 8 + rr; const size_t go = (size_t)(row0 + lr) * DM;
+        const LAS mixu32x2* yr = (const LAS mixu32x2*)(lds + lr * AROW);
+        float yv[4][4]; float ss = 0.f;
+#pragma unroll
+        for (int j = 0; j < 4; ++j) { const mixu32x2 w = yr[lane2 + 64 * j];
+            yv[j][0] = __uint_as_float(w.x << 16); yv[j][1] = __uint_as_float(w.x & 0xffff0000u); yv[j][2] = __uint_as_float(w.y << 16); yv[j][3] = __uint_as_float(w.y & 0xffff0000u);
+            ss += yv[j][0] * yv[j][0] + yv[j][1] * yv[j][1] + yv[j][2] * yv[j][2] + yv[j][3] * yv[j][3]; }
+        ss = wave_sum(ss);
+        const float rstd = rsqrtf(ss * (1.f / DM) + EPS);
+        float ss2 = 0.f; float4 xn[4];
+#pragma unroll
+        for (int j = 0; j < 4; ++j) { const int k = (lane2 + 64 * j) * 4;
+            float4 xr;
+            if constexpr (L0) xr = xa[rr][j];
+            else { const mixu32x2 w = xw[rr][j]; xr = make_float4(__uint_as_float(w.x << 16), __uint_as_float(w.x & 0xffff0000u), __uint_as_float(w.y << 16), __uint_as_float(w.y & 0xffff0000u)); }
+            xn[j].x = xr.x + v1[j].x * (yv[j][0] * rstd); xn[j].y = xr.y + v1[j].y * (yv[j][1] * rstd);
+            xn[j].z = xr.z + v1[j].z * (yv[j][2] * rstd); xn[j].w = xr.w + v1[j].w * (yv[j][3] * rstd);
+            if constexpr (L0) { mixu32x2 w; w.x = pk2(xn[j].x, xn[j].y); w.y = pk2(xn[j].z, xn[j].w); *(mixu32x2*)(p.x1b() + go + k) = w; }
+            else *(float4*)(p.out + go + k) = xn[j];
+            ss2 += xn[j].x * xn[j].x + xn[j].y * xn[j].y + xn[j].z * xn[j].z + xn[j].w * xn[j].w; }
+        if constexpr (L0) {
+            ss2 = wave_sum(ss2);
+            const float rstd2 = rsqrtf(ss2 * (1.f / DM) + EPS);
+#pragma unroll
+            for (int j = 0; j < 4; ++j) { const int k = (lane2 + 64 * j) * 4;
+                const pg8::f32x4 g2 = pv2[lane2 + 64 * j], s3 = pv3[lane2 + 64 * j];
+                uint2 o;
+                o.x = pk2(xn[j].x * rstd2 * g2[0] + s3[0], xn[j].y * rstd2 * g2[1] + s3[1]);
+                o.y = pk2(xn[j].z * rstd2 * g2[2] + s3[2], xn[j].w * rstd2 * g2[3] + s3[3]);
+                *(uint2*)(p.hb() + (size_t)(row0 + lr) * HLD + k) = o;
+                *(LAS mixu32x2*)(lds + lr * AROW + k * 2) = (mixu32x2){o.x, o.y}; }
+        }
+        __builtin_amdgcn_sched_barrier(0);
+    }
+}
 __device__ __forceinline__ void outproj_phase(LAS unsigned char* lds, const Params& p, int l, const float* xin) {
     int tid0 = threadIdx.x; asm volatile("" : "+v"(tid0));
     const int wid = __builtin_amdgcn_readfirstlane(tid0 >> 6);
     const __amdgpu_buffer_rsrc_t brs = __builtin_amdgcn_make_buffer_rsrc((void*)(p.wf_out() + (size_t)l * DM * DM), 0, DM * DM * 2, 0x00020000);
+    const bool have_q4 = gridDim.x == 256;
     for (int unit = vcu_index(); unit < MROWS / 64; unit += gridDim.x) {
         const int row0 = unit * 64, b = row0 / SEQ;
         int lane = tid0 & 63; asm volatile("" : "+v"(lane));
         const int c = lane & 31, hh = lane >> 5;
         {
             const unsigned short* Ag = p.mixb() + (size_t)row0 * MLD + lane * 8;
-#pragma unroll
-            for (int i = 0; i < 16; ++i) { const int r = wid * 8 + (i >> 1), half = i & 1;
-                __builtin_amdgcn_global_load_lds((const unsigned*)(Ag + (size_t)r * MLD + half * 512), (LAS unsigned*)(lds + r * AROW + half * 1024), 16, 0, 0); }
+            if (!have_q4) {
+#pragma unroll
+                for (int i = 0; i < 16; ++i) { const int r = wid * 8 + (i >> 1), half = i & 1;
+                    __builtin_amdgcn_global_load_lds((const unsigned*)(Ag + (size_t)r * MLD + half * 512), (LAS unsigned*)(lds + r * AROW + half * 1024), 16, 0, 0); }
+            } else {
+                const unsigned short* Aq = p.mixb() + (size_t)row0 * MLD + 512 + lane * 2;
+#pragma unroll
+                for (int i = 0; i < 8; ++i) { const int r = wid * 8 + i;
+                    __builtin_amdgcn_global_load_lds((const unsigned*)(Ag + (size_t)r * MLD), (LAS unsigned*)(lds + r * AROW), 16, 0, 0);
+                    __builtin_amdgcn_global_load_lds((const unsigned*)(Aq + (size_t)r * MLD), (LAS unsigned*)(lds + r * AROW + 1024), 4, 0, 0);
+                    __builtin_amdgcn_global_load_lds((const unsigned*)(Aq + (size_t)r * MLD + 128), (LAS unsigned*)(lds + r * AROW + 1280), 4, 0, 0); }
+            }
         }
         const int bvoff = lane * 16, bsoff = wid * 4 * 65536;
         const int rot = (((int)blockIdx.x >> 3) * 2 + ((int)blockIdx.x & 1)) & 63;
@@ -455,6 +561,17 @@
         }
         __syncthreads();
         int lane2 = tid0 & 63; asm volatile("" : "+v"(lane2));
+        float4 sm_gg = make_float4(0.f, 0.f, 0.f, 0.f), sm_sh = sm_gg, sm_sc = sm_gg, sm_pg[4], sm_gt[4];
+        if (l + 1 < DEPTH && tid0 < 256) {
+            const float* md2 = p.mod() + (size_t)((l + 1) * NB + b) * 3 * DM;
+            sm_gg = *(const float4*)(p.pre_g + (l + 1) * DM + tid0 * 4); sm_sh = *(const float4*)(md2 + tid0 * 4); sm_sc = *(const float4*)(md2 + DM + tid0 * 4);
+        }
+        {
+            const float* gate = p.mod() + (size_t)(l * NB + b) * 3 * DM + 2 * DM;
+            const float* pgp = p.post_g + l * DM;
+#pragma unroll
+            for (int j = 0; j < 4; ++j) { const int k = (lane2 + 64 * j) * 4; sm_pg[j] = *(const float4*)(pgp + k); sm_gt[j] = *(const float4*)(gate + k); }
+        }
         {
             const int c2 = lane2 & 31, hh2 = lane2 >> 5;
             LAS unsigned short* yw = (LAS unsigned short*)(lds + (4 * hh2) * AROW) + 128 * wid + c2;
@@ -465,68 +582,8 @@
 #pragma unroll
                     for (int i = 0; i < 16; ++i) yw[(32 * mt + (i & 3) + 8 * (i >> 2)) * (AROW / 2) + 32 * nt] = f2bf(acc[mt][nt][i]);
         }
-        float4 xa[8][4];
-        if (l == 0) {
-#pragma unroll
-            for (int rr = 0; rr < 8; ++rr)
-#pragma unroll
-                for (int j = 0; j < 4; ++j) xa[rr][j] = *(const float4*)(xin + (size_t)(row0 + wid * 8 + rr) * DM + (lane2 + 64 * j) * 4);
-        } else {
-#pragma unroll
-            for (int rr = 0; rr < 8; ++rr)
-#pragma unroll
-                for (int j = 0; j < 4; ++j) { const mixu32x2 w = *(const mixu32x2*)(p.x1b() + (size_t)(row0 + wid * 8 + rr) * DM + (lane2 + 64 * j) * 4);
-                    xa[rr][j] = make_float4(__uint_as_float(w.x << 16), __uint_as_float(w.x & 0xffff0000u), __uint_as_float(w.y << 16), __uint_as_float(w.y & 0xffff0000u)); }
-        }
-        float4 v1[4];
-        LAS pg8::f32x4* pv2 = (LAS pg8::f32x4*)(lds + 64 * AROW);
-        LAS pg8::f32x4* pv3 = pv2 + 256;
-        if (l + 1 < DEPTH && tid0 < 256) {
-            const float* md2 = p.mod() + (size_t)((l + 1) * NB + b) * 3 * DM;
-            const float4 gg = *(const float4*)(p.pre_g + (l + 1) * DM + tid0 * 4), sh = *(const float4*)(md2 + tid0 * 4), sc = *(const float4*)(md2 + DM + tid0 * 4);
-            pv2[tid0] = (pg8::f32x4){gg.x * (1.f + sc.x), gg.y * (1.f + sc.y), gg.z * (1.f + sc.z), gg.w * (1.f + sc.w)};
-            pv3[tid0] = (pg8::f32x4){sh.x, sh.y, sh.z, sh.w};
-        }
-        {
-            const float* gate = p.mod() + (size_t)(l * NB + b) * 3 * DM + 2 * DM;
-            const float* pgp = p.post_g + l * DM;
-#pragma unroll
-            for (int j = 0; j < 4; ++j) { const int k = (lane2 + 64 * j) * 4;
-                const float4 pg = *(const float4*)(pgp + k), gt = *(const float4*)(gate + k);
-                v1[j] = make_float4(pg.x * gt.x, pg.y * gt.y, pg.z * gt.z, pg.w * gt.w); }
-        }
-        __syncthreads();
-#pragma unroll
-        for (int rr = 0; rr < 8; ++rr) {
-            const int lr = wid * 8 + rr; const size_t go = (size_t)(row0 + lr) * DM;
-            const LAS mixu32x2* yr = (const LAS mixu32x2*)(lds + lr * AROW);
-            float yv[4][4]; float ss = 0.f;
-#pragma unroll
-            for (int j = 0; j < 4; ++j) { const mixu32x2 w = yr[lane2 + 64 * j];
-                yv[j][0] = __uint_as_float(w.x << 16); yv[j][1] = __uint_as_float(w.x & 0xffff0000u); yv[j][2] = __uint_as_float(w.y << 16); yv[j][3] = __uint_as_float(w.y & 0xffff0000u);
-                ss += yv[j][0] * yv[j][0] + yv[j][1] * yv[j][1] + yv[j][2] * yv[j][2] + yv[j][3] * yv[j][3]; }
-            ss = wave_sum(ss);
-            const float rstd = rsqrtf(ss * (1.f / DM) + EPS);
-            float ss2 = 0.f; float4 xn[4];
-#pragma unroll
-            for (int j = 0; j < 4; ++j) { const int k = (lane2 + 64 * j) * 4;
-                xn[j].x = xa[rr][j].x + v1[j].x * (yv[j][0] * rstd); xn[j].y = xa[rr][j].y + v1[j].y * (yv[j][1] * rstd);
-                xn[j].z = xa[rr][j].z + v1[j].z * (yv[j][2] * rstd); xn[j].w = xa[rr][j].w + v1[j].w * (yv[j][3] * rstd);
-                if (l + 1 < DEPTH) { mixu32x2 w; w.x = pk2(xn[j].x, xn[j].y); w.y = pk2(xn[j].z, xn[j].w); *(mixu32x2*)(p.x1b() + go + k) = w; }
-                else *(float4*)(p.out + go + k) = xn[j];
-                ss2 += xn[j].x * xn[j].x + xn[j].y * xn[j].y + xn[j].z * xn[j].z + xn[j].w * xn[j].w; }
-            if (l + 1 < DEPTH) {
-                ss2 = wave_sum(ss2);
-                const float rstd2 = rsqrtf(ss2 * (1.f / DM) + EPS);
-#pragma unroll
-                for (int j = 0; j < 4; ++j) { const int k = (lane2 + 64 * j) * 4;
-                    const pg8::f32x4 g2 = pv2[lane2 + 64 * j], s3 = pv3[lane2 + 64 * j];
-                    uint2 o;
-                    o.x = pk2(xn[j].x * rstd2 * g2[0] + s3[0], xn[j].y * rstd2 * g2[1] + s3[1]);
-                    o.y = pk2(xn[j].z * rstd2 * g2[2] + s3[2], xn[j].w * rstd2 * g2[3] + s3[3]);
-                    *(uint2*)(p.hb() + (size_t)(row0 + lr) * HLD + k) = o; }
-            }
-        }
+        if (l == 0) epi_rows<true>(lds, p, l, row0, wid, tid0, lane2, xin, sm_gg, sm_sh, sm_sc, sm_pg, sm_gt);
+        else        epi_rows<false>(lds, p, l, row0, wid, tid0, lane2, xin, sm_gg, sm_sh, sm_sc, sm_pg, sm_gt);
         __syncthreads();
     }
 }
@@ -813,7 +870,7 @@
     for (int j = 0; j < 4; ++j) r[j] = pk2(__uint_as_float(v[j] << 16) * f[2 * j], __uint_as_float(v[j] & 0xffff0000u) * f[2 * j + 1]);
     return r;
 }
-__device__ __forceinline__ void gla_logits_job(LAS unsigned char* lds, const Params& p, int l) {
+__device__ __forceinline__ void gla_logits_job(LAS unsigned char* lds, const Params& p, int l, const bool have_tile) {
     int tid = threadIdx.x; asm volatile("" : "+v"(tid));
     const int wid = __builtin_amdgcn_readfirstlane(tid >> 6), lane = tid & 63, c = lane & 31, hh = lane >> 5, h = wid >> 1, vt = wid & 1, th = tid & 127;
     const __amdgpu_buffer_rsrc_t wrs = __builtin_amdgcn_make_buffer_rsrc((void*)(p.wfg() + (size_t)l * 4 * 64 * 512), 0, 4 * 64 * 1024, 0x00020000);
@@ -824,7 +881,7 @@
         LAS float* bt = (LAS float*)(H + GU_BT);
         {
             const int kh = wid >> 2, nt = wid & 3;
-            {
+            if (!have_tile) {
                 const unsigned short* Ag = p.hb() + T0 * HLD + lane * 8;
 #pragma unroll
                 for (int i = 0; i < 16; ++i) { const int r = wid * 8 + (i >> 1), half = i & 1;
@@ -840,14 +897,18 @@
             f32x16 lg0, lg1;
 #pragma unroll
             for (int i = 0; i < 16; ++i) { lg0[i] = 0.f; lg1[i] = 0.f; }
+            bf16x8 fa0 = *(const LAS bf16x8*)(apl), fa1 = *(const LAS bf16x8*)(apl + 32 * GU_AROW);
             for (int s0 = 0; s0 < 32; s0 += 16) {
 #pragma unroll
                 for (int u = 0; u < 16; ++u) {
-                    const int s = s0 + u, sn = (s + 16 < 32) ? s + 16 : 31;
-                    lg0 = MFMA32(*(const LAS bf16x8*)(apl + s * 32), rb[u], lg0);
-                    lg1 = MFMA32(*(const LAS bf16x8*)(apl + 32 * GU_AROW + s * 32), rb[u], lg1);
+                    const int s = s0 + u, sn = (s + 16 < 32) ? s + 16 : 31, sa = (s + 1 < 32) ? s + 1 : 31;
+                    const bf16x8 na0 = *(const LAS bf16x8*)(apl + sa * 32), na1 = *(const LAS bf16x8*)(apl + 32 * GU_AROW + sa * 32);
+                    __builtin_amdgcn_sched_barrier(0);
+                    lg0 = MFMA32(fa0, rb[u], lg0);
+                    lg1 = MFMA32(fa1, rb[u], lg1);
                     __builtin_amdgcn_sched_barrier(0);
                     rb[u] = __builtin_bit_cast(bf16x8, __builtin_amdgcn_raw_buffer_load_b128(wrs, lane * 16, bso + sn * 1024, 0));
+                    fa0 = na0; fa1 = na1;
                     __builtin_amdgcn_sched_barrier(0);
                 }
             }
@@ -855,18 +916,20 @@
             LAS float* xr = (LAS float*)(lds + GU_XCH) + (nt * 32) * 64 + lane;
             if (kh == 1) {
 #pragma unroll
-                for (int i = 0; i < 16; ++i) { xr[i * 64] = lg0[i]; xr[(16 + i) * 64] = lg1[i]; }
+                for (int i = 0; i < 16; ++i) xr[i * 64] = lg0[i];
+            } else {
+#pragma unroll
+                for (int i = 0; i < 16; ++i) xr[(16 + i) * 64] = lg1[i];
             }
             __syncthreads();
-            if (kh == 0) {
+            {
                 const float gb = p.gate_b[l * 128 + 32 * nt + c];
                 LAS float* btn = (LAS float*)(lds + nt * GU_HEAD + GU_BT);
 #pragma unroll
                 for (int i = 0; i < 16; ++i) {
-                    const float x0 = lg0[i] + xr[i * 64] + gb, x1 = lg1[i] + xr[(16 + i) * 64] + gb;
-                    const int r = (i & 3) + 8 * (i >> 2) + 4 * hh;
-                    btn[r * G_BP + c] = (fminf(x0, 0.f) - __logf(1.f + __expf(-fabsf(x0)))) * (1.f / 16.f);
-                    btn[(32 + r) * G_BP + c] = (fminf(x1, 0.f) - __logf(1.f + __expf(-fabsf(x1)))) * (1.f / 16.f);
+                    const float x = (kh == 0 ? lg0[i] + xr[i * 64] : lg1[i] + xr[(16 + i) * 64]) + gb;
+                    const int r = (i & 3) + 8 * (i >> 2) + 4 * hh + (kh == 0 ? 0 : 32);
+                    btn[r * G_BP + c] = (fminf(x, 0.f) - __logf(1.f + __expf(-fabsf(x)))) * (1.f / 16.f);
                 }
             }
         }
@@ -884,14 +947,9 @@
             float off = 0.f;
 #pragma unroll
             for (int q = 0; q < 3; ++q) off += (q < seg) ? tot[q * 32 + d] : 0.f;
-#pragma unroll
-            for (int i = 0; i < 16; ++i) bt[(16 * seg + i) * G_BP + d] = v[i] + off;
-        }
-        __syncthreads();
-        {
-#pragma unroll
-            for (int i = 0; i < 16; ++i) { const int id = tid + 512 * i, row = id >> 7, col = id & 127;
-                p.bcum()[(T0 + row) * 128 + col] = ((const LAS float*)(lds + (col >> 5) * GU_HEAD + GU_BT))[row * G_BP + (col & 31)]; }
+            float* bg = p.bcum() + (T0 + 16 * seg) * 128 + h * 32 + d;
+#pragma unroll
+            for (int i = 0; i < 16; ++i) bg[(size_t)i * 128] = v[i] + off;
         }
         __syncthreads();
     }
@@ -938,7 +996,7 @@
 }
 constexpr int GO_BT = 0, GO_KS = 64 * G_BP * 4, GO_VT = GO_KS + 64 * G_P32, GO_ST = GO_VT + 64 * G_P64, GO_HEAD = GO_ST + 64 * G_P32;
 static_assert(4 * GO_HEAD <= LDS_BYTES, "gla out LDS map");
-__device__ __forceinline__ void gla_out_phase(LAS unsigned char* lds, const Params& p, int l) {
+__device__ __forceinline__ void gla_out_phase(LAS unsigned char* lds, const Params& p, int l, const bool keep_tile) {
     int tid = threadIdx.x; asm volatile("" : "+v"(tid));
     const int wid = __builtin_amdgcn_readfirstlane(tid >> 6), lane = tid & 63, c = lane & 31, hh = lane >> 5, h = wid >> 1, it = wid & 1, th = tid & 127;
     for (int unit = vcu_index(); unit < 256; unit += gridDim.x) {
@@ -1023,6 +1081,7 @@
 #pragma unroll
         for (int i = 0; i < 4; ++i) { const int id = th + 128 * i, row = id >> 3, part = id & 7; gate4[i] = *(const u32x4*)(p.pb() + (T0 + row) * PBLD + GG + h * 64 + part * 8); }
         __syncthreads();
+        u32x4 rk[4];
 #pragma unroll
         for (int i = 0; i < 4; ++i) {
             const int id = th + 128 * i, row = id >> 3, part = id & 7;
@@ -1037,8 +1096,14 @@
                 r[j] = pk2(o0 * gn[2 * j] * fsilu(g0), o1 * gn[2 * j + 1] * fsilu(g1));
             }
             *(u32x4*)(p.mixb() + (T0 + row) * MLD + 768 + h * 64 + part * 8) = r;
-        }
-        __syncthreads();
+            rk[i] = r;
+        }
+        __syncthreads();
+        if (keep_tile) {
+#pragma unroll
+            for (int i = 0; i < 4; ++i) { const int id = th + 128 * i, row = id >> 3, part = id & 7;
+                *(LAS u32x4*)(lds + row * 2064 + (768 + h * 64 + part * 8) * 2) = rk[i]; }
+        }
     }
 }
 
@@ -1164,9 +1229,10 @@
         volatile LAS unsigned* tm = (volatile LAS unsigned*)((LAS unsigned char*)g_lds + TM_OFF);
         __builtin_amdgcn_s_waitcnt(0);
         const unsigned r = tm[3]; tm[3] = r + 1u;
-        (void)xb_add(&b.bar[XB_TSUB(b.x)], 1u);
+        const unsigned old = xb_add(&b.bar[XB_TSUB(b.x)], 1u);
+        if (old + 1u == (r + 1u) * 32u) (void)xb_add(&b.bar[XB_TGEN(b.x)], 1u);
         __builtin_amdgcn_fence(__ATOMIC_ACQUIRE, "agent");
-        XB_SPIN(xb_ld(&b.bar[XB_TSUB(b.x)]) < (r + 1u) * 32u, b.bar);
+        XB_SPIN(xb_ld(&b.bar[XB_TGEN(b.x)]) < r + 1u, b.bar);
         asm volatile("s_waitcnt vmcnt(0)" ::: "memory");
     }
     __syncthreads();
@@ -1174,6 +1240,36 @@
 __device__ __forceinline__ void seam_barrier(const XcdBarrier& b) {
     const unsigned tmode = __builtin_amdgcn_readfirstlane(((volatile LAS unsigned*)((LAS unsigned char*)g_lds + TM_OFF))[0]);
     if (tmode) team_barrier(b); else xcd_barrier(b);
+}
+
+constexpr int TOUCH_OFF = LDS_BYTES - 32 - 1024;
+template <int KIB> __device__ __forceinline__ void touch_region(const void* base, LAS unsigned char* lds) {
+    int t = threadIdx.x; asm volatile("" : "+v"(t));
+    const int u = vcu_index();
+    if (u < 256) {
+        const unsigned char* q = (const unsigned char*)base + (size_t)u * (KIB * 8192) + (t >> 6) * (KIB * 1024) + (t & 63) * 16;
+#pragma unroll
+        for (int i = 0; i < KIB; ++i) __builtin_amdgcn_global_load_lds((const unsigned*)(q + i * 1024), (LAS unsigned*)(lds + TOUCH_OFF), 16, 0, 0);
+    }
+}
+
+__device__ __forceinline__ void touch_mix_rows(const unsigned short* mixb, LAS unsigned char* lds) {
+    int t = threadIdx.x; asm volatile("" : "+v"(t));
+    const int u = vcu_index();
+    if (u < 256) {
+        const unsigned short* q = mixb + (size_t)(u * 64 + (t >> 6) * 8) * MLD + (t & 63) * 8;
+#pragma unroll
+        for (int i = 0; i < 8; ++i) __builtin_amdgcn_global_load_lds((const unsigned*)(q + (size_t)i * MLD), (LAS unsigned*)(lds + TOUCH_OFF), 16, 0, 0);
+    }
+}
+constexpr int POSL_OFF = 140288;
+static_assert(POSL_OFF >= pg8::STAGE_BYTES && POSL_OFF + 4096 <= TOUCH_OFF && POSL_OFF >= 64 * op4::AROW + 8192, "positions LDS slot");
+__device__ __forceinline__ int gemm_vblock() { return (gridDim.x == 256) ? (vcu_index() & 31) * 8 + (vcu_index() >> 5) : (int)blockIdx.x; }
+__device__ __forceinline__ void stage_positions(LAS unsigned char* lds, const Params& p) {
+    int t = threadIdx.x; asm volatile("" : "+v"(t));
+    pg8::StaticOrder S; S.init(MROWS, NMAIN, gridDim.x, gemm_vblock());
+    LAS int* posl = (LAS int*)(lds + POSL_OFF);
+    for (int i = t; i < 4 * 256; i += NTHREADS) { pg8::Unit uu; if (S.next(i >> 8, uu)) posl[i] = p.pos[uu.pm * 256 + (i & 255)]; }
 }
 
 #define LAUNDER() int tid_ = threadIdx.x, bid_ = blockIdx.x; asm volatile("" : "+v"(tid_)); asm volatile("" : "+s"(bid_))
@@ -1188,37 +1284,41 @@
 #define DUPN(k) (1 + ((PROBE_DUP >> (k)) & 1))
     {
         LAUNDER();
+        phase_wprep(tid_, bid_, p, lds);
+        __syncthreads();
+        if (tid_ == 0) { unsigned nloc, nx; xcd_barrier_complete(gbar.bar, gbar.x, nloc, nx); bst[0] = nloc; bst[1] = nx; }
+        team_setup(gbar);
         const int blk0 = vcu_index();
         NormRows R; norm_issue<0, 4>(tid_, p.x, blk0 < MROWS / 64 ? blk0 : 0, R);
         asm volatile("" ::: "memory");
-        phase_wprep(tid_, bid_, p, lds); phase_wprep_out(tid_, bid_, p); phase_wprep_fold(tid_, bid_, p);
+        phase_wprep_out(tid_, bid_, p); phase_wprep_fold(tid_, bid_, p);
         __syncthreads();
         phase_mod(tid_, bid_, p, smem);
         asm volatile("" ::: "memory");
         xcd_barrier(gbar);
-        team_setup(gbar);
-        if (blk0 < MROWS / 64) { norm_issue<4, 8>(tid_, p.x, blk0, R); norm_finish<0, 8>(tid_, p, 0, blk0, R); }
+        if (blk0 < MROWS / 64) { NormCoef C; norm_coef(tid_, p, 0, blk0, C); norm_issue<4, 8>(tid_, p.x, blk0, R); norm_finish<0, 8>(tid_, p, 0, blk0, R, C, lds, true); }
     }
     for (int blk = vcu_index() + gridDim.x; blk < MROWS / 64; blk += gridDim.x) {
         LAUNDER();
-        NormRows R; norm_issue<0, 8>(tid_, p.x, blk, R);
-        norm_finish<0, 8>(tid_, p, 0, blk, R);
-    }
-    xcd_barrier(gbar);
+        NormRows R; NormCoef C; norm_coef(tid_, p, 0, blk, C); norm_issue<0, 8>(tid_, p.x, blk, R);
+        norm_finish<0, 8>(tid_, p, 0, blk, R, C, lds, false);
+    }
+    touch_region<3>(p.wt_in(), lds);
+    stage_positions(lds, p);
+    seam_barrier(gbar);
     for (int l = 0; l < DEPTH; ++l) {
         const float* xin = l == 0 ? p.x : p.out;
         const bool job_first = (vcu_index() & 1) != 0;
-        if (job_first) mix::gla_logits_job(lds, p, l);
+        if (job_first) mix::gla_logits_job(lds, p, l, gridDim.x == 256);
         for (int r_ = 0; r_ < DUPN(1); ++r_) {
             pg8::Gemm g{p.hb(), p.wt_in() + (size_t)l * NMAIN * DM, MROWS, NMAIN, DM, HLD};
-            pg8::StaticOrder S; S.init(MROWS, NMAIN, gridDim.x, (gridDim.x == 256) ? (vcu_index() & 31) * 8 + (vcu_index() >> 5) : (int)blockIdx.x);
-            LAS int* posl = (LAS int*)(lds + pg8::STAGE_BYTES);
-            for (int i = threadIdx.x; i < 4 * 256; i += NTHREADS) { pg8::Unit uu; if (S.next(i >> 8, uu)) posl[i] = p.pos[uu.pm * 256 + (i & 255)]; }
-            __syncthreads();
+            pg8::StaticOrder S; S.init(MROWS, NMAIN, gridDim.x, gemm_vblock());
+            LAS int* posl = (LAS int*)(lds + POSL_OFF);
             pg8::EpiProj E{p.pb(), posl};
-            pg8::gemm_phase<pg8::EpiProj, pg8::StaticOrder>(lds, g, S, E);
-        }
-        if (!job_first) mix::gla_logits_job(lds, p, l);
+            const pg8::JobPrefetch jp{lds, p.hb() + (size_t)vcu_index() * 64 * HLD, !job_first && gridDim.x == 256};
+            pg8::gemm_phase<pg8::EpiProj, pg8::StaticOrder>(lds, g, S, E, jp);
+        }
+        if (!job_first) mix::gla_logits_job(lds, p, l, gridDim.x == 256);
         seam_barrier(gbar);
         for (int r_ = 0; r_ < DUPN(7); ++r_) mix::ret_u_phase(lds, p);
         for (int r_ = 0; r_ < DUPN(8); ++r_) mix::gla_u_phase(lds, p, l);
@@ -1227,10 +1327,12 @@
         for (int r_ = 0; r_ < DUPN(2); ++r_) mix::attn_phase(lds, p, l);
         seam_barrier(gbar);
         for (int r_ = 0; r_ < DUPN(3); ++r_) mix::ret_out_phase(lds, p);
-        for (int r_ = 0; r_ < DUPN(9); ++r_) mix::gla_out_phase(lds, p, l);
+        for (int r_ = 0; r_ < DUPN(9); ++r_) mix::gla_out_phase(lds, p, l, gridDim.x == 256);
+        touch_region<1>(p.wf_out() + (size_t)l * DM * DM, lds);
+        touch_mix_rows(p.mixb(), lds);
         seam_barrier(gbar);
         for (int r_ = 0; r_ < ((l == 0) ? DUPN(4) : 1); ++r_) op4::outproj_phase(lds, p, l, xin);
-        if (l + 1 < DEPTH) seam_barrier(gbar);
+        if (l + 1 < DEPTH) { touch_region<3>(p.wt_in() + (size_t)(l + 1) * NMAIN * DM, lds); stage_positions(lds, p); seam_barrier(gbar); }
     }
 }
 
```

Measured after the change: 482.2 us. 1.08x faster.
